# Performance work log

Hardware: AMD Instinct MI355X
Metric: run time of the kernel (lower is better)

## Reference

```python
import math
import jax, jax.numpy as jnp
from jax import lax
import numpy as np

D_MODEL = 2048
BATCH = 4
SEQ = 2048
DEPTH = 4
DEC_BATCH = 2
DEC_SEQ = 16384

GRID_W = 64
NA_HEADS = 16
NA_HEAD_DIM = 64
NA_WIDTH = NA_HEADS * NA_HEAD_DIM
NA_KH_MAX = 8
NA_KW = 16
LRU_WIDTH = 512
LRU_BLOCKS = 8
LRU_BLOCK_DIM = LRU_WIDTH // LRU_BLOCKS
LRU_CONV = 4
LRU_C = 8.0
S5_WIDTH = 512
S5_GROUP = 16
S5_GROUPS = S5_WIDTH // S5_GROUP
S5_STATE = 64
MIX_WIDTH = NA_WIDTH + LRU_WIDTH + S5_WIDTH
IN_WIDTH = 3 * NA_WIDTH + 2 * LRU_WIDTH + S5_WIDTH
D_FF = 4 * D_MODEL
EPS = 1e-6


def _rmsnorm(x, g):
    xf = x.astype(jnp.float32)
    y = xf * lax.rsqrt(jnp.mean(xf * xf, axis=-1, keepdims=True) + EPS)
    return (y * g.astype(jnp.float32)).astype(x.dtype)


def _neighbourhood_attention(q, k, v, rpb):
    b, t, _ = q.shape
    rows = t // GRID_W
    kh = min(NA_KH_MAX, rows)
    shp = (b, rows, GRID_W, NA_HEADS, NA_HEAD_DIM)
    q = q.reshape(shp) * (NA_HEAD_DIM ** -0.5)
    k = k.reshape(shp)
    v = v.reshape(shp)
    cols = np.arange(GRID_W)
    col_start = np.clip(cols - NA_KW // 2, 0, GRID_W - NA_KW)
    col_idx = col_start[:, None] + np.arange(NA_KW)[None, :]
    dc_idx = col_idx - cols[:, None] + (NA_KW - 1)
    bias_cols = rpb[:, :, dc_idx]

    def row_block(r):
        rs = jnp.clip(r - kh // 2, 0, rows - kh)
        k_rows = lax.dynamic_slice_in_dim(k, rs, kh, axis=1)
        v_rows = lax.dynamic_slice_in_dim(v, rs, kh, axis=1)
        k_win = k_rows[:, :, col_idx]
        v_win = v_rows[:, :, col_idx]
        q_r = lax.dynamic_index_in_dim(q, r, axis=1, keepdims=False)
        s = jnp.einsum('bwhd,bawkhd->bwhak', q_r, k_win).astype(jnp.float32)
        dr = rs + jnp.arange(kh) - r + (NA_KH_MAX - 1)
        bias = jnp.take(bias_cols, dr, axis=1)
        s = s + jnp.transpose(bias, (2, 0, 1, 3)).astype(jnp.float32)[None]
        p = jax.nn.softmax(s.reshape(b, GRID_W, NA_HEADS, kh * NA_KW), axis=-1)
        p = p.reshape(b, GRID_W, NA_HEADS, kh, NA_KW).astype(v.dtype)
        return jnp.einsum('bwhak,bawkhd->bwhd', p, v_win)

    out = lax.map(row_block, jnp.arange(rows))
    return jnp.transpose(out, (1, 0, 2, 3, 4)).reshape(b, t, NA_WIDTH)


def _linear_scan(a, u, reverse):
    def combine(e1, e2):
        a1, b1 = e1
        a2, b2 = e2
        return a1 * a2, a2 * b1 + b2
    return lax.associative_scan(combine, (a, u), reverse=reverse, axis=1)[1]


def _rglru_direction(xc, w_a, b_a, w_x, b_x, lam, reverse):
    bsz, t, _ = xc.shape
    xb = xc.reshape(bsz, t, LRU_BLOCKS, LRU_BLOCK_DIM)
    r = jax.nn.sigmoid(jnp.einsum('btnj,njk->btnk', xb, w_a).reshape(bsz, t, LRU_WIDTH) + b_a)
    i = jax.nn.sigmoid(jnp.einsum('btnj,njk->btnk', xb, w_x).reshape(bsz, t, LRU_WIDTH) + b_x)
    log_a = LRU_C * r.astype(jnp.float32) * jax.nn.log_sigmoid(lam.astype(jnp.float32))
    a = jnp.exp(log_a)
    mult = jnp.sqrt(-jnp.expm1(2.0 * log_a))
    u = mult * (i * xc).astype(jnp.float32)
    return _linear_scan(a, u, reverse)


def _rglru_branch(xr, gate, conv_w, conv_b, w_a, b_a, w_x, b_x, lam):
    t = xr.shape[1]
    left = LRU_CONV // 2
    xp = jnp.pad(xr, ((0, 0), (left, LRU_CONV - 1 - left), (0, 0)))
    xc = sum(xp[:, j:j + t] * conv_w[j] for j in range(LRU_CONV)) + conv_b
    h = (_rglru_direction(xc, w_a[0], b_a[0], w_x[0], b_x[0], lam[0], False)
         + _rglru_direction(xc, w_a[1], b_a[1], w_x[1], b_x[1], lam[1], True))
    return h.astype(xr.dtype) * jax.nn.gelu(gate)


def _s5_direction(u, a_re, a_im, log_dt, b_re, b_im, c_re, c_im, reverse):
    f32 = jnp.float32
    a_re = a_re.astype(f32)
    a_im = a_im.astype(f32)
    b_re = b_re.astype(f32)
    b_im = b_im.astype(f32)
    dt = jnp.exp(log_dt.astype(f32))[:, None]
    mag = jnp.exp(a_re * dt)
    lb_re = mag * jnp.cos(a_im * dt)
    lb_im = mag * jnp.sin(a_im * dt)
    den = a_re * a_re + a_im * a_im
    n_re = lb_re - 1.0
    n_im = lb_im
    co_re = (n_re * a_re + n_im * a_im) / den
    co_im = (n_im * a_re - n_re * a_im) / den
    bb_re = co_re[..., None] * b_re - co_im[..., None] * b_im
    bb_im = co_re[..., None] * b_im + co_im[..., None] * b_re
    in_re = jnp.einsum('btgh,gph->btgp', u, bb_re)
    in_im = jnp.einsum('btgh,gph->btgp', u, bb_im)
    ar = jnp.broadcast_to(lb_re, in_re.shape)
    ai = jnp.broadcast_to(lb_im, in_re.shape)

    def combine(e1, e2):
        ar1, ai1, br1, bi1 = e1
        ar2, ai2, br2, bi2 = e2
        return (ar1 * ar2 - ai1 * ai2, ar1 * ai2 + ai1 * ar2,
                ar2 * br1 - ai2 * bi1 + br2, ar2 * bi1 + ai2 * br1 + bi2)

    _, _, s_re, s_im = lax.associative_scan(combine, (ar, ai, in_re, in_im), reverse=reverse, axis=1)
    return (jnp.einsum('btgp,ghp->btgh', s_re, c_re.astype(f32))
            - jnp.einsum('btgp,ghp->btgh', s_im, c_im.astype(f32)))


def _s5_branch(xs, a_re, a_im, log_dt, b_re, b_im, c_re, c_im, d, w_glu, b_glu):
    bsz, t, _ = xs.shape
    xf = xs.astype(jnp.float32)
    u = xf.reshape(bsz, t, S5_GROUPS, S5_GROUP)
    y = (_s5_direction(u, a_re[0], a_im[0], log_dt[0], b_re[0], b_im[0], c_re[0], c_im[0], False)
         + _s5_direction(u, a_re[1], a_im[1], log_dt[1], b_re[1], b_im[1], c_re[1], c_im[1], True))
    y = y.reshape(bsz, t, S5_WIDTH) + d.astype(jnp.float32) * xf
    y = jax.nn.gelu(y).astype(xs.dtype)
    return y * jax.nn.sigmoid(y @ w_glu + b_glu)


def _mixer(h, w_in, na_rpb, lru_conv_w, lru_conv_b, lru_w_a, lru_b_a, lru_w_x, lru_b_x, lru_lambda,
           s5_a_re, s5_a_im, s5_log_dt, s5_b_re, s5_b_im, s5_c_re, s5_c_im, s5_d, s5_w_glu, s5_b_glu,
           g_out, w_out):
    z = h @ w_in
    q, k, v, xr, gate, xs = jnp.split(
        z, [NA_WIDTH, 2 * NA_WIDTH, 3 * NA_WIDTH, 3 * NA_WIDTH + LRU_WIDTH, 3 * NA_WIDTH + 2 * LRU_WIDTH], axis=-1)
    ya = _neighbourhood_attention(q, k, v, na_rpb)
    yb = _rglru_branch(xr, gate, lru_conv_w, lru_conv_b, lru_w_a, lru_b_a, lru_w_x, lru_b_x, lru_lambda)
    yc = _s5_branch(xs, s5_a_re, s5_a_im, s5_log_dt, s5_b_re, s5_b_im, s5_c_re, s5_c_im, s5_d, s5_w_glu, s5_b_glu)
    ga, gb, gc = jnp.split(g_out, [NA_WIDTH, NA_WIDTH + LRU_WIDTH])
    y = jnp.concatenate([_rmsnorm(ya, ga), _rmsnorm(yb, gb), _rmsnorm(yc, gc)], axis=-1)
    return y @ w_out


def _trunk(x, norm_mix_g, w_in, na_rpb, lru_conv_w, lru_conv_b, lru_w_a, lru_b_a, lru_w_x, lru_b_x,
           lru_lambda, s5_a_re, s5_a_im, s5_log_dt, s5_b_re, s5_b_im, s5_c_re, s5_c_im, s5_d, s5_w_glu,
           s5_b_glu, g_out, w_out, norm_mlp_g, w_mlp_up, w_mlp_down, final_g):
    for l in range(DEPTH):
        h = _rmsnorm(x, norm_mix_g[l])
        x = x + _mixer(h, w_in[l], na_rpb[l], lru_conv_w[l], lru_conv_b[l], lru_w_a[l], lru_b_a[l],
                       lru_w_x[l], lru_b_x[l], lru_lambda[l], s5_a_re[l], s5_a_im[l], s5_log_dt[l],
                       s5_b_re[l], s5_b_im[l], s5_c_re[l], s5_c_im[l], s5_d[l], s5_w_glu[l], s5_b_glu[l],
                       g_out[l], w_out[l])
        h = _rmsnorm(x, norm_mlp_g[l])
        x = x + jnp.square(jax.nn.relu(h @ w_mlp_up[l])) @ w_mlp_down[l]
    return _rmsnorm(x, final_g)


def setup_inputs(seed: int = 0) -> dict:
    key = jax.random.key(seed)
    ks = jax.random.split(key, 32)
    f32 = jnp.float32
    L = DEPTH

    def nrm(k, shape, scale):
        return jax.random.normal(k, shape, f32) * scale

    x_prompt = nrm(ks[0], (BATCH, SEQ, D_MODEL), 1.0)
    x_sample = nrm(ks[1], (DEC_BATCH, DEC_SEQ, D_MODEL), 1.0)
    norm_mix_g = 1.0 + nrm(ks[2], (L, D_MODEL), 0.02)
    w_in = nrm(ks[3], (L, D_MODEL, IN_WIDTH), D_MODEL ** -0.5)
    na_rpb = nrm(ks[4], (L, NA_HEADS, 2 * NA_KH_MAX - 1, 2 * NA_KW - 1), 0.1)
    lru_conv_w = nrm(ks[5], (L, LRU_CONV, LRU_WIDTH), LRU_CONV ** -0.5)
    lru_conv_b = nrm(ks[6], (L, LRU_WIDTH), 0.01)
    lru_w_a = nrm(ks[7], (L, 2, LRU_BLOCKS, LRU_BLOCK_DIM, LRU_BLOCK_DIM), LRU_BLOCK_DIM ** -0.5)
    lru_b_a = nrm(ks[8], (L, 2, LRU_WIDTH), 0.01)
    lru_w_x = nrm(ks[9], (L, 2, LRU_BLOCKS, LRU_BLOCK_DIM, LRU_BLOCK_DIM), LRU_BLOCK_DIM ** -0.5)
    lru_b_x = nrm(ks[10], (L, 2, LRU_WIDTH), 0.01)
    a_pow = jax.random.uniform(ks[11], (L, 2, LRU_WIDTH), f32, 0.9, 0.999)
    s_l = a_pow ** (1.0 / LRU_C)
    lru_lambda = jnp.log(s_l) - jnp.log1p(-s_l)
    n_idx = jnp.arange(S5_STATE, dtype=f32)
    s5_a_re = -0.5 + nrm(ks[12], (L, 2, S5_GROUPS, S5_STATE), 0.01)
    s5_a_im = math.pi * n_idx + nrm(ks[13], (L, 2, S5_GROUPS, S5_STATE), 0.01)
    s5_log_dt = jax.random.uniform(ks[14], (L, 2, S5_GROUPS), f32, math.log(1e-3), math.log(1e-1))
    s5_b_re = nrm(ks[15], (L, 2, S5_GROUPS, S5_STATE, S5_GROUP), (2 * S5_GROUP) ** -0.5)
    s5_b_im = nrm(ks[16], (L, 2, S5_GROUPS, S5_STATE, S5_GROUP), (2 * S5_GROUP) ** -0.5)
    s5_c_re = nrm(ks[17], (L, 2, S5_GROUPS, S5_GROUP, S5_STATE), (2 * S5_STATE) ** -0.5)
    s5_c_im = nrm(ks[18], (L, 2, S5_GROUPS, S5_GROUP, S5_STATE), (2 * S5_STATE) ** -0.5)
    s5_d = nrm(ks[19], (L, S5_WIDTH), 1.0)
    s5_w_glu = nrm(ks[20], (L, S5_WIDTH, S5_WIDTH), S5_WIDTH ** -0.5)
    s5_b_glu = nrm(ks[21], (L, S5_WIDTH), 0.01)
    g_out = 1.0 + nrm(ks[22], (L, MIX_WIDTH), 0.02)
    w_out = nrm(ks[23], (L, MIX_WIDTH, D_MODEL), MIX_WIDTH ** -0.5)
    norm_mlp_g = 1.0 + nrm(ks[24], (L, D_MODEL), 0.02)
    w_mlp_up = nrm(ks[25], (L, D_MODEL, D_FF), D_MODEL ** -0.5)
    w_mlp_down = nrm(ks[26], (L, D_FF, D_MODEL), D_FF ** -0.5)
    final_g = 1.0 + nrm(ks[27], (D_MODEL,), 0.02)
    return {'x_prompt': x_prompt, 'x_sample': x_sample, 'norm_mix_g': norm_mix_g, 'w_in': w_in,
            'na_rpb': na_rpb, 'lru_conv_w': lru_conv_w, 'lru_conv_b': lru_conv_b, 'lru_w_a': lru_w_a,
            'lru_b_a': lru_b_a, 'lru_w_x': lru_w_x, 'lru_b_x': lru_b_x, 'lru_lambda': lru_lambda,
            's5_a_re': s5_a_re, 's5_a_im': s5_a_im, 's5_log_dt': s5_log_dt, 's5_b_re': s5_b_re,
            's5_b_im': s5_b_im, 's5_c_re': s5_c_re, 's5_c_im': s5_c_im, 's5_d': s5_d,
            's5_w_glu': s5_w_glu, 's5_b_glu': s5_b_glu, 'g_out': g_out, 'w_out': w_out,
            'norm_mlp_g': norm_mlp_g, 'w_mlp_up': w_mlp_up, 'w_mlp_down': w_mlp_down, 'final_g': final_g}


def reference(x_prompt, x_sample, norm_mix_g, w_in, na_rpb, lru_conv_w, lru_conv_b, lru_w_a, lru_b_a,
              lru_w_x, lru_b_x, lru_lambda, s5_a_re, s5_a_im, s5_log_dt, s5_b_re, s5_b_im, s5_c_re,
              s5_c_im, s5_d, s5_w_glu, s5_b_glu, g_out, w_out, norm_mlp_g, w_mlp_up, w_mlp_down, final_g):
    weights = (norm_mix_g, w_in, na_rpb, lru_conv_w, lru_conv_b, lru_w_a, lru_b_a, lru_w_x, lru_b_x,
               lru_lambda, s5_a_re, s5_a_im, s5_log_dt, s5_b_re, s5_b_im, s5_c_re, s5_c_im, s5_d,
               s5_w_glu, s5_b_glu, g_out, w_out, norm_mlp_g, w_mlp_up, w_mlp_down, final_g)
    y_prompt = _trunk(x_prompt, *weights)
    y_sample = _trunk(x_sample, *weights)
    return (y_prompt, y_sample)
```

## Files before the change

kernel.hip:

```cpp
#include <hip/hip_runtime.h>
#include <cstdio>
#include <cstdint>
namespace pg8 {
#define PG8_LAS __attribute__((address_space(3)))
typedef unsigned short bf16_t;
typedef short bf16x8 __attribute__((ext_vector_type(8)));
typedef float f32x4 __attribute__((ext_vector_type(4)));
typedef unsigned u32x4 __attribute__((ext_vector_type(4)));
constexpr int BM = 256, BK = 64, HALF = 128, HTB = HALF * BK * 2  , STAGE_BYTES = 8 * HTB, NXCD = 8, WGM = 8;

__host__ __device__ __forceinline__ int lds_byte(int r, int c) { const int st = (r >> 4) * 2 + (c >> 5), rr = r & 15, cc = c & 31, ob = rr * 64 + cc * 2; return st * 1024 + (ob ^ (((ob >> 9) & 1) << 5)); }
__host__ __device__ __forceinline__ void stage_rc(int b, int& R, int& C) { const int st = b / 1024, sb = b % 1024, swz = sb ^ (((sb >> 9) & 1) << 5); R = (st >> 1) * 16 + swz / 64; C = (st & 1) * 32 + (swz % 64) / 2; }
__host__ __device__ __forceinline__ int perm32(int rho) { const int n = rho >> 4, i = rho & 15; return 8 * (i >> 2) + 4 * n + (i & 3); }

struct Unit { int pm, pn; };
struct Gemm { const bf16_t* A; const bf16_t* Bt; int M, N, K; };

struct StaticOrder {
    int nM, nN, nwg, G, c;
    __host__ __device__ void init(int M, int N, int G_, int c_) { nM = M / BM; nN = N / BM; nwg = nM * nN; G = G_; c = c_; }
    __host__ __device__ bool next(int i, Unit& u) const {
        const long L = (long)i * G + c; if (L >= nwg) return false;
        int wgid = (int)L; { const int q = nwg / NXCD, r = nwg % NXCD, xcd = wgid % NXCD, off = wgid / NXCD; wgid = (xcd < r ? xcd * (q + 1) : r * (q + 1) + (xcd - r) * q) + off; }
        const int nig = WGM * nN, gid = wgid / nig, fm = gid * WGM, gsz = (nM - fm) < WGM ? (nM - fm) : WGM;
        u.pm = fm + ((wgid % nig) % gsz); u.pn = (wgid % nig) / gsz; return true;
    }
    __device__ __forceinline__ void a_ready(const Unit&) const {}
    __device__ __forceinline__ void done(const Unit&) const {}
};
__device__ __forceinline__ unsigned cvt_pk_bf16(float lo, float hi) { unsigned r; asm volatile("v_cvt_pk_bf16_f32 %0, %1, %2" : "=v"(r) : "v"(lo), "v"(hi)); return r; }
template <int ACT> struct EpiBf16 {
    static constexpr bool PERM = true, AFTER_DRAIN = false, HAS_PRE = true;
    bf16_t* O; int ldc; const unsigned long long* SS; PG8_LAS float* tbl;
    template <class Sched> __device__ __forceinline__ void pre_all(const Sched& S, int tid) const {
        unsigned long long v[12]; Unit u;
#pragma unroll
        for (int i = 0; i < 12; ++i) { v[i] = 0ull; if (S.next(i, u)) v[i] = SS[u.pm * BM + (tid & 255)]; }
#pragma unroll
        for (int i = 0; i < 12; ++i) if (tid < 256 && S.next(i, u)) tbl[i * 256 + tid] = 1.f / sqrtf((float)v[i] * (1.f / 1048576.f / 2048.f) + 1e-6f);
    }
    __device__ __forceinline__ void operator()(const f32x4 (&acc)[2][2][4][2], const Unit& u, int wr, int wc, int fr, int fq, int slot) const {
        const int row0 = u.pm * BM + wr * 64 + fr; const int col0 = u.pn * BM + wc * 64 + 8 * fq;
        const unsigned ta = (unsigned)(size_t)(tbl + slot * 256 + wr * 64 + fr);
        float rs[2][4];
#pragma unroll
        for (int ai = 0; ai < 2; ++ai)
#pragma unroll
            for (int m = 0; m < 4; ++m) asm volatile("ds_read_b32 %0, %1 offset:%2" : "=v"(rs[ai][m]) : "v"(ta), "i"((ai * HALF + m * 16) * 4));
        asm volatile("s_waitcnt lgkmcnt(0)" : "+v"(rs[0][0]), "+v"(rs[0][1]), "+v"(rs[0][2]), "+v"(rs[0][3]), "+v"(rs[1][0]), "+v"(rs[1][1]), "+v"(rs[1][2]), "+v"(rs[1][3]));
#pragma unroll
        for (int ai = 0; ai < 2; ++ai)
#pragma unroll
            for (int m = 0; m < 4; ++m) { bf16_t* rowp = O + (size_t)(row0 + ai * HALF + m * 16) * ldc + col0; const float r = rs[ai][m];
#pragma unroll
                for (int bj = 0; bj < 2; ++bj) { f32x4 v0 = acc[ai][bj][m][0] * r, v1 = acc[ai][bj][m][1] * r;
                    if (ACT == 1) {
#pragma unroll
                        for (int j = 0; j < 4; ++j) { const float a = fmaxf(v0[j], 0.f), b = fmaxf(v1[j], 0.f); v0[j] = a * a; v1[j] = b * b; } }
                    u32x4 w; w.x = cvt_pk_bf16(v0[0], v0[1]); w.y = cvt_pk_bf16(v0[2], v0[3]); w.z = cvt_pk_bf16(v1[0], v1[1]); w.w = cvt_pk_bf16(v1[2], v1[3]);
                    *(u32x4*)(rowp + bj * 32) = w; } }
    }
};
struct EpiResid {
    static constexpr bool PERM = true, AFTER_DRAIN = false, HAS_PRE = false;
    const float* Xin0; const float* Xin1; int split; float* Xout; int ldc; bf16_t* XB; unsigned long long* SS;
    __device__ __forceinline__ void operator()(const f32x4 (&acc)[2][2][4][2], const Unit& u, int wr, int wc, int fr, int fq, int) const {
        const int row0 = u.pm * BM + wr * 64 + fr, col0 = u.pn * BM + wc * 64 + 8 * fq;
        const float* Xin = (u.pm * BM < split) ? Xin0 : Xin1 - (size_t)split * ldc;
#pragma unroll
        for (int am = 0; am < 4; ++am) { const int ai = am >> 1, m0 = (am & 1) * 2;
            f32x4 xf[2][2][2]; u32x4 xr[2][2];
            if (Xin0) {
#pragma unroll
                for (int mm = 0; mm < 2; ++mm) { const size_t ro = (size_t)(row0 + ai * HALF + (m0 + mm) * 16) * ldc + col0;
#pragma unroll
                    for (int bj = 0; bj < 2; ++bj) { xf[mm][bj][0] = *(const f32x4*)(Xin + ro + bj * 32); xf[mm][bj][1] = *(const f32x4*)(Xin + ro + bj * 32 + 4); } }
            } else {
#pragma unroll
                for (int mm = 0; mm < 2; ++mm)
#pragma unroll
                    for (int bj = 0; bj < 2; ++bj) xr[mm][bj] = *(const u32x4*)(XB + (size_t)(row0 + ai * HALF + (m0 + mm) * 16) * ldc + col0 + bj * 32);
            }
            asm volatile("" ::: "memory");
#pragma unroll
            for (int mm = 0; mm < 2; ++mm) { const int m = m0 + mm; const int row = row0 + ai * HALF + m * 16; const size_t ro = (size_t)row * ldc + col0; float ss = 0.f;
#pragma unroll
                for (int bj = 0; bj < 2; ++bj) { f32x4 x0, x1;
                    if (Xin0) { x0 = xf[mm][bj][0]; x1 = xf[mm][bj][1]; }
                    else { const u32x4 w = xr[mm][bj];
                        x0 = (f32x4){__uint_as_float(w.x << 16), __uint_as_float(w.x & 0xffff0000u), __uint_as_float(w.y << 16), __uint_as_float(w.y & 0xffff0000u)};
                        x1 = (f32x4){__uint_as_float(w.z << 16), __uint_as_float(w.z & 0xffff0000u), __uint_as_float(w.w << 16), __uint_as_float(w.w & 0xffff0000u)}; }
                    x0 = x0 + acc[ai][bj][m][0]; x1 = x1 + acc[ai][bj][m][1];
                    if (Xout) { *(f32x4*)(Xout + ro + bj * 32) = x0; *(f32x4*)(Xout + ro + bj * 32 + 4) = x1; }
                    else { u32x4 w; w.x = cvt_pk_bf16(x0[0], x0[1]); w.y = cvt_pk_bf16(x0[2], x0[3]); w.z = cvt_pk_bf16(x1[0], x1[1]); w.w = cvt_pk_bf16(x1[2], x1[3]); *(u32x4*)(XB + ro + bj * 32) = w;
#pragma unroll
                        for (int j = 0; j < 4; ++j) { const float lo = __uint_as_float(w[j] << 16), hi = __uint_as_float(w[j] & 0xffff0000u); ss += lo * lo + hi * hi; } } }
                if (!Xout) { ss += __shfl_xor(ss, 16); ss += __shfl_xor(ss, 32); if (fq == 0) atomicAdd(SS + row, (unsigned long long)(ss * 1048576.f + 0.5f)); } }
            asm volatile("" ::: "memory");
        }
    }
};
struct EpiGlu {
    static constexpr bool PERM = true, AFTER_DRAIN = false, HAS_PRE = false;
    const bf16_t* YG; bf16_t* Y; const float* bias; int ldy; int ycol0;
    __device__ __forceinline__ void operator()(const f32x4 (&acc)[2][2][4][2], const Unit& u, int wr, int wc, int fr, int fq, int) const {
        const int row0 = u.pm * BM + wr * 64 + fr; const int col0 = u.pn * BM + wc * 64 + 8 * fq;
        f32x4 bb[2][2];
#pragma unroll
        for (int bj = 0; bj < 2; ++bj) { bb[bj][0] = *(const f32x4*)(bias + col0 + bj * 32); bb[bj][1] = *(const f32x4*)(bias + col0 + bj * 32 + 4); }
#pragma unroll
        for (int ai = 0; ai < 2; ++ai) {
            u32x4 gl[4][2];
#pragma unroll
            for (int m = 0; m < 4; ++m)
#pragma unroll
                for (int bj = 0; bj < 2; ++bj) gl[m][bj] = *(const u32x4*)(YG + (size_t)(row0 + ai * HALF + m * 16) * 512 + col0 + bj * 32);
            asm volatile("" ::: "memory");
#pragma unroll
            for (int m = 0; m < 4; ++m) { const int row = row0 + ai * HALF + m * 16;
#pragma unroll
                for (int bj = 0; bj < 2; ++bj) { const int col = col0 + bj * 32; const u32x4 g = gl[m][bj];
                    const f32x4 v0 = acc[ai][bj][m][0] + bb[bj][0], v1 = acc[ai][bj][m][1] + bb[bj][1];
                    float o[8];
#pragma unroll
                    for (int j = 0; j < 4; ++j) { const unsigned gw0 = g[j >> 1], gw1 = g[2 + (j >> 1)];
                        const float y0 = __uint_as_float((j & 1) ? (gw0 & 0xffff0000u) : (gw0 << 16)), y1 = __uint_as_float((j & 1) ? (gw1 & 0xffff0000u) : (gw1 << 16));
                        o[j] = y0 * __builtin_amdgcn_rcpf(1.f + __expf(-v0[j])); o[4 + j] = y1 * __builtin_amdgcn_rcpf(1.f + __expf(-v1[j])); }
                    u32x4 w; w.x = cvt_pk_bf16(o[0], o[1]); w.y = cvt_pk_bf16(o[2], o[3]); w.z = cvt_pk_bf16(o[4], o[5]); w.w = cvt_pk_bf16(o[6], o[7]);
                    *(u32x4*)(Y + (size_t)row * ldy + ycol0 + col) = w; } }
            asm volatile("" ::: "memory");
        }
    }
};

template <class Epi, class Sched, bool ALIGN_EPI = false, bool SP2 = false>
__device__ __forceinline__ void gemm_phase(PG8_LAS unsigned char* lds, const Gemm g, const Sched& S, const Epi& E) {
    int tid_ = threadIdx.x; asm volatile("" : "+v"(tid_));
    const int tid = tid_, wid = __builtin_amdgcn_readfirstlane(tid >> 6), lane = tid & 63, wr = wid >> 2, wc = wid & 3, fr = lane & 15, fq = lane >> 4;
    const int K = g.K, nt = K / BK;
    unsigned voffA[2], voffB[2];
#pragma unroll
    for (int i = 0; i < 2; ++i) { int R, C; stage_rc(tid * 16 + i * 8192, R, C); const int Rb = Epi::PERM ? (64 * (R >> 5) + perm32(R & 31)) : R;
        voffA[i] = (unsigned)(R * K + C) * 2u; voffB[i] = (unsigned)(Rb * K + C) * 2u; }
    const size_t kstep = (size_t)(BK * 2);
    const size_t hstep = (size_t)HALF * K * 2;
    const size_t hstepB = Epi::PERM ? (size_t)32 * K * 2 : hstep;
    const size_t tstep = 2 * hstep;
    const unsigned ldsw = (unsigned)wid * 1024u;
    const int aoff = lds_byte(wr * 64 + fr, fq * 8), boff = lds_byte(wc * 32 + fr, fq * 8);
#define PG8_SA(b, h) (((b) * 2 + (h)) * HTB)
#define PG8_SB(b, h) ((4 + (b) * 2 + (h)) * HTB)
#define PG8_STAGE(bufoff, gbase, voff) do { _Pragma("unroll") for (int _i = 0; _i < 2; ++_i) \
        __builtin_amdgcn_global_load_lds((const unsigned*)((const char*)(gbase) + (voff)[_i]), (PG8_LAS unsigned*)(lds + (bufoff) + ldsw + _i * 8192), 16, 0, 0); } while (0)
#define PG8_LDA(dst, b, h) do { _Pragma("unroll") for (int m = 0; m < 4; ++m) _Pragma("unroll") for (int k = 0; k < 2; ++k) dst[m][k] = *(const PG8_LAS bf16x8*)(lds + PG8_SA(b, h) + aoff + m * 2048 + k * 1024); } while (0)
#define PG8_LDB(dst, b, h) do { _Pragma("unroll") for (int n = 0; n < 2; ++n) _Pragma("unroll") for (int k = 0; k < 2; ++k) dst[n][k] = *(const PG8_LAS bf16x8*)(lds + PG8_SB(b, h) + boff + n * 2048 + k * 1024); } while (0)
#define PG8_MMA(ai, bj, At, Bt) do { __builtin_amdgcn_s_setprio(1); _Pragma("unroll") for (int m = 0; m < 4; ++m) _Pragma("unroll") for (int n = 0; n < 2; ++n) _Pragma("unroll") for (int k = 0; k < 2; ++k) \
        acc[ai][bj][m][n] = __builtin_amdgcn_mfma_f32_16x16x32_bf16(Bt[n][k], At[m][k], acc[ai][bj][m][n], 0, 0, 0); __builtin_amdgcn_s_setprio(0); } while (0)
#define PG8_WAIT_V(n) asm volatile("s_waitcnt vmcnt(" #n ")" ::: "memory")
#define PG8_WAIT_L(n) asm volatile("s_waitcnt lgkmcnt(" #n ")" ::: "memory")
#define PG8_BAR __builtin_amdgcn_s_barrier()
#define PG8_SCHED __builtin_amdgcn_sched_barrier(0)
    Unit cur, nxt; int ui = 0;
    if (!S.next(0, cur)) return;
    if constexpr (Epi::HAS_PRE) E.pre_all(S, tid);
    f32x4 acc[2][2][4][2];
#pragma unroll
    for (int a = 0; a < 2; ++a)
#pragma unroll
        for (int b = 0; b < 2; ++b)
#pragma unroll
            for (int m = 0; m < 4; ++m)
#pragma unroll
                for (int n = 0; n < 2; ++n) acc[a][b][m][n] = (f32x4){0.f, 0.f, 0.f, 0.f};
    bf16x8 At[4][2], B0[2][2], B1[2][2];
    const char* cA = (const char*)g.A + (size_t)cur.pm * tstep; const char* cB = (const char*)g.Bt + (size_t)cur.pn * tstep;
    S.a_ready(cur);
    if constexpr (SP2) {
        PG8_STAGE(PG8_SB(0, 0), cB, voffB); PG8_STAGE(PG8_SB(0, 1), cB + hstepB, voffB); PG8_STAGE(PG8_SA(0, 0), cA, voffA); PG8_STAGE(PG8_SA(0, 1), cA + hstep, voffA);
        if (wr == 1) PG8_BAR;
        PG8_WAIT_V(2); PG8_BAR;
        PG8_STAGE(PG8_SB(1, 0), cB + kstep, voffB); PG8_STAGE(PG8_SA(1, 0), cA + kstep, voffA); PG8_STAGE(PG8_SB(1, 1), cB + hstepB + kstep, voffB);
        PG8_WAIT_V(6); PG8_BAR;
    } else {
        PG8_STAGE(PG8_SB(0, 0), cB, voffB); PG8_STAGE(PG8_SA(0, 0), cA, voffA); PG8_STAGE(PG8_SB(0, 1), cB + hstepB, voffB); PG8_STAGE(PG8_SA(0, 1), cA + hstep, voffA);
        if (wr == 1) PG8_BAR;
        PG8_WAIT_V(4); PG8_BAR;
        PG8_STAGE(PG8_SB(1, 0), cB + kstep, voffB); PG8_STAGE(PG8_SA(1, 0), cA + kstep, voffA); PG8_STAGE(PG8_SB(1, 1), cB + hstepB + kstep, voffB);
        PG8_WAIT_V(6); PG8_BAR;
    }
    for (;;) {
        const bool has_next = S.next(ui + 1, nxt);
        const char* nA = has_next ? (const char*)g.A + (size_t)nxt.pm * tstep : cA; const char* nB = has_next ? (const char*)g.Bt + (size_t)nxt.pn * tstep : cB;
        for (int t = 0; t < nt; t += 2) {
            const bool last = (t == nt - 2);
            const char* a1 = cA + (size_t)(t + 1) * kstep;
            const char* a2 = last ? nA : cA + (size_t)(t + 2) * kstep; const char* b2 = last ? nB : cB + (size_t)(t + 2) * kstep;
            const char* a3 = a2 + kstep; const char* b3 = b2 + kstep;
            if (last && has_next) S.a_ready(nxt);
            if constexpr (SP2) {
            PG8_LDB(B0, 0, 0); PG8_LDB(B1, 0, 1); PG8_SCHED; PG8_LDA(At, 0, 0); PG8_STAGE(PG8_SA(1, 1), a1 + hstep, voffA);
            PG8_WAIT_V(8); PG8_WAIT_L(0); PG8_BAR; PG8_MMA(0, 0, At, B0); PG8_MMA(0, 1, At, B1); PG8_BAR; PG8_SCHED;
            PG8_LDA(At, 0, 1); PG8_STAGE(PG8_SB(0, 0), b2, voffB); PG8_STAGE(PG8_SB(0, 1), b2 + hstepB, voffB); PG8_STAGE(PG8_SA(0, 0), a2, voffA);
            PG8_WAIT_V(8); PG8_WAIT_L(0); PG8_BAR; PG8_MMA(1, 0, At, B0); PG8_MMA(1, 1, At, B1); PG8_BAR; PG8_SCHED;
            PG8_LDB(B0, 1, 0); PG8_LDB(B1, 1, 1); PG8_SCHED; PG8_LDA(At, 1, 0); PG8_STAGE(PG8_SA(0, 1), a2 + hstep, voffA);
            PG8_WAIT_V(8); PG8_WAIT_L(0); PG8_BAR; PG8_MMA(0, 0, At, B0); PG8_MMA(0, 1, At, B1); PG8_BAR; PG8_SCHED;
            PG8_LDA(At, 1, 1); PG8_STAGE(PG8_SB(1, 0), b3, voffB); PG8_STAGE(PG8_SB(1, 1), b3 + hstepB, voffB); PG8_STAGE(PG8_SA(1, 0), a3, voffA);
            PG8_WAIT_V(8); PG8_WAIT_L(0); PG8_BAR; PG8_MMA(1, 0, At, B0); PG8_MMA(1, 1, At, B1); PG8_BAR; PG8_SCHED;
            } else {
            PG8_LDB(B0, 0, 0); PG8_SCHED; PG8_LDA(At, 0, 0); PG8_STAGE(PG8_SA(1, 1), a1 + hstep, voffA);
            PG8_WAIT_L(8); PG8_BAR; PG8_WAIT_L(0); PG8_MMA(0, 0, At, B0); PG8_BAR; PG8_SCHED;
            PG8_LDB(B1, 0, 1); PG8_STAGE(PG8_SB(0, 0), b2, voffB);
            PG8_BAR; PG8_WAIT_L(0); PG8_MMA(0, 1, At, B1); PG8_BAR;
            PG8_LDA(At, 0, 1); PG8_STAGE(PG8_SA(0, 0), a2, voffA);
            PG8_BAR; PG8_WAIT_L(0); PG8_MMA(1, 0, At, B0); PG8_BAR; PG8_SCHED;
            PG8_STAGE(PG8_SB(0, 1), b2 + hstepB, voffB);
            PG8_WAIT_V(6); PG8_BAR; PG8_MMA(1, 1, At, B1); PG8_BAR;
            PG8_LDB(B0, 1, 0); PG8_SCHED; PG8_LDA(At, 1, 0); PG8_STAGE(PG8_SA(0, 1), a2 + hstep, voffA);
            PG8_WAIT_L(8); PG8_BAR; PG8_WAIT_L(0); PG8_MMA(0, 0, At, B0); PG8_BAR; PG8_SCHED;
            PG8_LDB(B1, 1, 1); PG8_STAGE(PG8_SB(1, 0), b3, voffB);
            PG8_BAR; PG8_WAIT_L(0); PG8_MMA(0, 1, At, B1); PG8_BAR;
            PG8_LDA(At, 1, 1); PG8_STAGE(PG8_SA(1, 0), a3, voffA);
            PG8_BAR; PG8_WAIT_L(0); PG8_MMA(1, 0, At, B0); PG8_BAR; PG8_SCHED;
            PG8_STAGE(PG8_SB(1, 1), b3 + hstepB, voffB);
            PG8_WAIT_V(6); PG8_BAR; PG8_MMA(1, 1, At, B1); PG8_BAR;
            }
        }
        if constexpr (ALIGN_EPI) { if (wr == 0) PG8_BAR; }
        if constexpr (!Epi::AFTER_DRAIN) { E(acc, cur, wr, wc, fr, fq, ui); S.done(cur); }
        if (!has_next) break;
#pragma unroll
        for (int a = 0; a < 2; ++a)
#pragma unroll
            for (int b = 0; b < 2; ++b)
#pragma unroll
                for (int m = 0; m < 4; ++m)
#pragma unroll
                    for (int n = 0; n < 2; ++n) acc[a][b][m][n] = (f32x4){0.f, 0.f, 0.f, 0.f};
        cur = nxt; cA = nA; cB = nB; ++ui;
        if constexpr (ALIGN_EPI) { if (wr == 1) PG8_BAR; }
    }
    PG8_WAIT_V(0);
    if constexpr (!ALIGN_EPI) { if (wr == 0) PG8_BAR; }
    PG8_BAR;
    if constexpr (Epi::AFTER_DRAIN) { E.fused(acc, cur, wr, wc, fr, fq, lds, wid, lane); S.done(cur); }
#undef PG8_SA
#undef PG8_SB
#undef PG8_STAGE
#undef PG8_LDA
#undef PG8_LDB
#undef PG8_MMA
#undef PG8_WAIT_V
#undef PG8_WAIT_L
#undef PG8_BAR
#undef PG8_SCHED
}
}

#ifndef MK_ONE_LAUNCH
#define MK_ONE_LAUNCH 1
#endif
#ifndef PROBE_GN2
#define PROBE_GN2 0
#endif
#ifndef PROBE_FIN2
#define PROBE_FIN2 0
#endif
#ifndef PROBE_CAR2
#define PROBE_CAR2 0
#endif
#ifndef PROBE_BAR2
#define PROBE_BAR2 0
#endif
#ifndef PROBE_WIN2
#define PROBE_WIN2 0
#endif
#ifndef PROBE_GLU2
#define PROBE_GLU2 0
#endif
#ifndef PROBE_WOUT2
#define PROBE_WOUT2 0
#endif
#ifndef PROBE_DN2
#define PROBE_DN2 0
#endif
#ifndef PROBE_UP2
#define PROBE_UP2 0
#endif
#ifndef PROBE_PRO2
#define PROBE_PRO2 0
#endif
#ifndef PROBE_NA2
#define PROBE_NA2 0
#endif
#ifndef PROBE_SCAN2
#define PROBE_SCAN2 0
#endif
constexpr int NWAVES = 8, NTHR = 512;
constexpr int DM = 2048, NTOK = 40960, ZW = 4608, DFF = 8192, DEPTH = 4;
constexpr int ZK = 1024, ZV = 2048, ZXR = 3072, ZGT = 3584, ZXS = 4096;
constexpr int MLPC = 8192, NMLPC = NTOK / MLPC;
constexpr int LCH = 32, NLCH = NTOK / LCH;
constexpr int SCH = 64, NSCH = NTOK / SCH;
constexpr float EPS = 1e-6f;
constexpr int PH_PER_LAYER = 14, NPHASE = DEPTH * PH_PER_LAYER + 1;

constexpr size_t MiB = 1u << 20;
constexpr size_t WS_CTL = 0, CTL_ZERO_BYTES = 2 * MiB;
constexpr size_t WS_SS = 65536;
constexpr size_t WS_WIN = 2 * MiB, WS_WOUT = 20 * MiB, WS_WUP = 28 * MiB, WS_WDN = 60 * MiB, WS_WGLU = 92 * MiB;
constexpr size_t WS_TLB = 93 * MiB;
constexpr size_t WS_TBB = 93 * MiB + 65536;
constexpr size_t WS_H = 96 * MiB;
constexpr size_t WS_Z = 256 * MiB;
constexpr size_t WS_Y = 616 * MiB;
constexpr size_t WS_YG = 776 * MiB;
constexpr size_t WS_HF = 816 * MiB;
constexpr size_t WS_TBBF = 94 * MiB;
constexpr size_t WS_TCF = 94 * MiB + 524288;
constexpr size_t WS_TWF = 95 * MiB;
constexpr size_t WS_LAGG = 896 * MiB;
constexpr size_t WS_LCIN = 906 * MiB;
constexpr size_t WS_SEND = 912 * MiB;
constexpr size_t WS_SCIN = 932 * MiB;
constexpr size_t WS_SSQ = 952 * MiB, SSQ_BYTES = (size_t)DEPTH * 2 * NTOK * 8;
constexpr size_t WS_END = 956 * MiB;
constexpr int CW_BAR = 4096;

constexpr int RING_OFF = 0, RING_BYTES = 131072;
constexpr int XTRA_OFF = RING_BYTES, XTRA_BYTES = 12288;
constexpr int LDSCTL_OFF = 163840 - 1024, MISC_OFF = LDSCTL_OFF + 320;
constexpr int LDS_BYTES = 163840;
static_assert(MISC_OFF + 128 <= LDS_BYTES, "LDS map");

#define GAS __attribute__((address_space(1)))
#define LAS __attribute__((address_space(3)))
typedef unsigned short bf16;
typedef unsigned v4u __attribute__((ext_vector_type(4)));
typedef unsigned v2u __attribute__((ext_vector_type(2)));
typedef float f32x4 __attribute__((ext_vector_type(4)));
typedef float f32x2 __attribute__((ext_vector_type(2)));
#define LDS_WAIT() asm volatile("s_waitcnt lgkmcnt(0)" ::: "memory")
#define VM_WAIT() asm volatile("s_waitcnt vmcnt(0)" ::: "memory")
__device__ __forceinline__ unsigned f2bf(float f) { unsigned u = __builtin_bit_cast(unsigned, f); return (u + 0x7fffu + ((u >> 16) & 1u)) >> 16; }
typedef __bf16 bf16x2_t __attribute__((ext_vector_type(2)));
__device__ __forceinline__ unsigned pk2(float lo, float hi) { const f32x2 v = {lo, hi}; return __builtin_bit_cast(unsigned, __builtin_convertvector(v, bf16x2_t)); }
__device__ __forceinline__ unsigned pk2s(float lo, float hi) { return f2bf(lo) | (f2bf(hi) << 16); }
__device__ __forceinline__ float frcp(float x) { return __builtin_amdgcn_rcpf(x); }
__device__ __forceinline__ float fsqrt_(float x) { return __builtin_amdgcn_sqrtf(x); }
__device__ __forceinline__ float bf2f(unsigned b) { return __builtin_bit_cast(float, b << 16); }
__device__ __forceinline__ float bflo(unsigned w) { return __builtin_bit_cast(float, w << 16); }
__device__ __forceinline__ float bfhi(unsigned w) { return __builtin_bit_cast(float, w & 0xffff0000u); }
__device__ __forceinline__ float wave_sum(float v) {
#pragma unroll
    for (int o = 1; o < 64; o <<= 1) v += __shfl_xor(v, o);
    return v;
}
__device__ __forceinline__ float wave_max(float v) {
#pragma unroll
    for (int o = 1; o < 64; o <<= 1) v = fmaxf(v, __shfl_xor(v, o));
    return v;
}
__device__ __forceinline__ float sigmoidf_(float x) { return frcp(1.f + __expf(-x)); }
__device__ __forceinline__ float gelu_tanh(float x) { const float y = 0.7978845608028654f * (x + 0.044715f * x * x * x); const float e = __expf(2.f * y); return x - x * frcp(e + 1.f); }
__device__ __forceinline__ void seq_of(int tok, int& s0, int& T) { if (tok < 8192) { s0 = tok & ~2047; T = 2048; } else { s0 = 8192 + ((tok - 8192) & ~16383); T = 16384; } }

#define XB_TMO      128
#define XB_XCNT(j)  (256  + 64 * (j))
#define XB_XSUB(j)  (1280 + 64 * (j))
#define XB_XGEN(j)  (2304 + 64 * (j))
#define XB_TOP      3328
#define XB_TOPGEN   3392
#define XCD_BAR_WORDS 3456
#define XB_SPIN_CAP (1u << 18)

__device__ __forceinline__ unsigned xb_ld(unsigned* p)              { return __hip_atomic_load(p, __ATOMIC_RELAXED, __HIP_MEMORY_SCOPE_AGENT); }
__device__ __forceinline__ unsigned xb_add(unsigned* p, unsigned v) { return __hip_atomic_fetch_add(p, v, __ATOMIC_RELAXED, __HIP_MEMORY_SCOPE_AGENT); }
__device__ __forceinline__ unsigned xb_xcc_id() { return (unsigned)__builtin_amdgcn_s_getreg((3 << 11) | 20) & 0xFu; }
#define XB_SPIN(cond, bar) do { unsigned _sp = 0; while (cond) { __builtin_amdgcn_s_sleep(1); \
    if ((++_sp & 255u) == 0u) { if (xb_ld(&(bar)[XB_TMO])) break; if (_sp > XB_SPIN_CAP) { atomicAdd(&(bar)[XB_TMO], 1u); break; } } } } while (0)

struct XcdBarrier {
    unsigned* bar; unsigned x;
    volatile LAS unsigned* st;
};

__device__ __forceinline__ XcdBarrier xcd_barrier_post(unsigned* bar, volatile LAS unsigned* st) {
    XcdBarrier b; b.bar = bar; b.x = xb_xcc_id(); b.st = st;
    if (threadIdx.x == 0) (void)xb_add(&bar[XB_XCNT(b.x)], 1u);
    return b;
}
__device__ __forceinline__ void xcd_barrier_complete(unsigned* bar, unsigned x, unsigned& nloc, unsigned& nx) {
    const unsigned G = gridDim.x * gridDim.y * gridDim.z;
    unsigned sum, cnt, mine, sp = 0u;
    for (;;) {
        sum = 0u; cnt = 0u; mine = 0u;
#pragma unroll
        for (unsigned j = 0; j < 16; ++j) { const unsigned c = xb_ld(&bar[XB_XCNT(j)]); sum += c; cnt += (c > 0u) ? 1u : 0u; mine = (j == x) ? c : mine; }
        if (sum == G) break;
        __builtin_amdgcn_s_sleep(1);
        if ((++sp & 255u) == 0u) { if (xb_ld(&bar[XB_TMO])) break; if (sp > XB_SPIN_CAP) { atomicAdd(&bar[XB_TMO], 1u); break; } }
    }
    nloc = mine > 0u ? mine : 1u; nx = cnt > 0u ? cnt : 1u;
}

__device__ __forceinline__ void xcd_barrier(const XcdBarrier& b) {
    asm volatile("s_waitcnt vmcnt(0)" ::: "memory");
    __syncthreads();
    if (threadIdx.x == 0) {
        unsigned* bar = b.bar;
        __builtin_amdgcn_s_waitcnt(0);
        unsigned nloc = b.st[0], nx = b.st[1];
        if (nloc == 0u) { xcd_barrier_complete(bar, b.x, nloc, nx); b.st[0] = nloc; b.st[1] = nx; }
        const unsigned old = xb_add(&bar[XB_XSUB(b.x)], 1u);
        const unsigned gen = old / nloc;
        if (old + 1u == (gen + 1u) * nloc) {
            __builtin_amdgcn_fence(__ATOMIC_RELEASE, "agent");
            asm volatile("s_waitcnt vmcnt(0)" ::: "memory");
            const unsigned og = xb_add(&bar[XB_TOP], 1u);
            const unsigned tg = og / nx;
            if (og + 1u == (tg + 1u) * nx) xb_add(&bar[XB_TOPGEN], 1u);
            else XB_SPIN(xb_ld(&bar[XB_TOPGEN]) == tg, bar);
            __builtin_amdgcn_fence(__ATOMIC_ACQUIRE, "agent");
            xb_add(&bar[XB_XGEN(b.x)], 1u);
            asm volatile("s_waitcnt vmcnt(0)" ::: "memory");
        } else {
            XB_SPIN(xb_ld(&bar[XB_XGEN(b.x)]) == gen, bar);
            __builtin_amdgcn_fence(__ATOMIC_ACQUIRE, "agent");
            asm volatile("s_waitcnt vmcnt(0)" ::: "memory");
        }
    }
    __syncthreads();
}


struct Args { const float* in[28]; float* out; unsigned char* ws; int ph_lo, ph_hi; };
struct Frame {
    LAS unsigned char* lds; unsigned char* ldsg;
    int tid, lane, wave, vcu, G;
};
enum { I_XP = 0, I_XS, I_NMG, I_WIN, I_RPB, I_CW, I_CB, I_LWA, I_LBA, I_LWX, I_LBX, I_LAM, I_ARE, I_AIM, I_LDT, I_BRE, I_BIM, I_CRE, I_CIM, I_SD, I_WGLU, I_BGLU, I_GOUT, I_WOUT, I_NLG, I_WUP, I_WDN, I_FING };

__device__ __forceinline__ void transpose_item(const float* W, int K, int N, bf16* WT, LAS float* scr, int item, int lane, const float* gk) {
    const int nblk = N / 32, kb = item / nblk, nb = item % nblk, k0 = 64 * kb, n0 = 32 * nb;
    float wv[32];
#pragma unroll
    for (int i = 0; i < 32; ++i) wv[i] = W[(size_t)(k0 + 2 * i + (lane >> 5)) * N + n0 + (lane & 31)];
    if (gk) {
#pragma unroll
        for (int i = 0; i < 32; ++i) wv[i] *= gk[k0 + 2 * i + (lane >> 5)]; }
#pragma unroll
    for (int i = 0; i < 32; ++i) scr[(2 * i + (lane >> 5)) * 33 + (lane & 31)] = wv[i];
    LDS_WAIT();
    const int c = lane & 7;
#pragma unroll
    for (int j = 0; j < 4; ++j) { const int n = (lane >> 3) + 8 * j; const LAS float* s = scr + (8 * c) * 33 + n;
        v4u o; o.x = pk2(s[0 * 33], s[1 * 33]); o.y = pk2(s[2 * 33], s[3 * 33]); o.z = pk2(s[4 * 33], s[5 * 33]); o.w = pk2(s[6 * 33], s[7 * 33]);
        *(v4u*)(WT + (size_t)(n0 + n) * K + k0 + 8 * c) = o; }
    LDS_WAIT();
}

__device__ __forceinline__ void xb_row(const float* xrow, bf16* orow, unsigned long long* ss, int lane) {
    const f32x4* xr = (const f32x4*)xrow + lane; f32x4 v[8]; float s = 0.f;
#pragma unroll
    for (int j = 0; j < 8; ++j) { v[j] = xr[64 * j]; s += (v[j].x * v[j].x + v[j].y * v[j].y) + (v[j].z * v[j].z + v[j].w * v[j].w); }
    s = wave_sum(s); if (lane == 0) *ss = (unsigned long long)(s * 1048576.f + 0.5f);
    v2u* o8 = (v2u*)orow + lane;
#pragma unroll
    for (int j = 0; j < 8; ++j) { v2u o; o.x = pk2(v[j].x, v[j].y); o.y = pk2(v[j].z, v[j].w); o8[64 * j] = o; }
}

__device__ __forceinline__ void norm_row_bf16(const float* xrow, const float* g, bf16* orow, int lane) {
    const f32x4* xr = (const f32x4*)xrow + lane; const f32x4* gr = (const f32x4*)g + lane;
    f32x4 v[8]; float s = 0.f;
#pragma unroll
    for (int j = 0; j < 8; ++j) { v[j] = xr[64 * j]; s += (v[j].x * v[j].x + v[j].y * v[j].y) + (v[j].z * v[j].z + v[j].w * v[j].w); }
    const float rstd = 1.f / sqrtf(wave_sum(s) * (1.f / DM) + EPS);
    v2u* o8 = (v2u*)orow + lane;
#pragma unroll
    for (int j = 0; j < 8; ++j) { const f32x4 gg = gr[64 * j]; v2u o; o.x = pk2(v[j].x * rstd * gg.x, v[j].y * rstd * gg.y); o.y = pk2(v[j].z * rstd * gg.z, v[j].w * rstd * gg.w); o8[64 * j] = o; }
}
__device__ __forceinline__ const float* x_row(const Args& a, int l, int row) {
    if (l == 0) return row < 8192 ? a.in[I_XP] + (size_t)row * DM : a.in[I_XS] + (size_t)(row - 8192) * DM;
    return a.out + (size_t)row * DM;
}

__device__ __forceinline__ void ph_prologue(const Args& a, const Frame& F, int l) {
    int tid = threadIdx.x; asm volatile("" : "+v"(tid)); int lane = tid & 63; (void)lane;
    LAS float* scr = (LAS float*)(F.lds + RING_OFF + F.wave * 16384);
    const int gw = F.vcu * NWAVES + F.wave, NGW = F.G * NWAVES;
    constexpr int I_IN = (DM / 64) * (ZW / 32), I_OUT = (DM / 64) * (DM / 32), I_UP = (DM / 64) * (DFF / 32), I_DN = (DFF / 64) * (DM / 32), I_GL = (512 / 64) * (512 / 32);
    constexpr int NITEMS = I_IN + I_OUT + I_UP + I_DN + I_GL;
    unsigned char* ws = a.ws;
    for (int it = gw; it < NITEMS; it += NGW) {
        int r = it;
        if (r < I_IN) { transpose_item(a.in[I_WIN] + (size_t)l * DM * ZW, DM, ZW, (bf16*)(ws + WS_WIN), scr, r, lane, a.in[I_NMG] + (size_t)l * DM); continue; } r -= I_IN;
        if (r < I_OUT) { transpose_item(a.in[I_WOUT] + (size_t)l * DM * DM, DM, DM, (bf16*)(ws + WS_WOUT), scr, r, lane, nullptr); continue; } r -= I_OUT;
        if (r < I_UP) { transpose_item(a.in[I_WUP] + (size_t)l * DM * DFF, DM, DFF, (bf16*)(ws + WS_WUP), scr, r, lane, a.in[I_NLG] + (size_t)l * DM); continue; } r -= I_UP;
        if (r < I_DN) { transpose_item(a.in[I_WDN] + (size_t)l * DFF * DM, DFF, DM, (bf16*)(ws + WS_WDN), scr, r, lane, nullptr); continue; } r -= I_DN;
        transpose_item(a.in[I_WGLU] + (size_t)l * 512 * 512, 512, 512, (bf16*)(ws + WS_WGLU), scr, r, lane, nullptr);
    }
    { const int gt = F.vcu * NTHR + tid;
      if (gt < 4096) {
        const int dir = gt >> 11, g = (gt >> 6) & 31, p = gt & 63; const size_t ix = ((size_t)(l * 2 + dir) * 32 + g) * 64 + p;
        const double are = (double)a.in[I_ARE][ix], aim = (double)a.in[I_AIM][ix]; const double ldt = (double)a.in[I_LDT][(l * 2 + dir) * 32 + g];
        double e = 1.0; { const double x8 = ldt * 0.125; for (int n = 20; n >= 1; --n) e = 1.0 + e * x8 / (double)n; e = e * e; e = e * e; e = e * e; }
        const double dt = e;
        double mag = 1.0; { const double x = are * dt; for (int n = 14; n >= 1; --n) mag = 1.0 + mag * x / (double)n; }
        const double th = aim * dt; const double kq = __builtin_rint(th * 0.15915494309189535); const double r = th - kq * 6.283185307179586476925;
        const double r2 = r * r; double c = 1.0, s = 1.0;
        for (int n = 15; n >= 1; --n) { c = 1.0 - c * r2 / (double)((2 * n - 1) * (2 * n)); s = 1.0 - s * r2 / (double)((2 * n) * (2 * n + 1)); }
        s *= r;
        const double lbr = mag * c, lbi = mag * s, den = are * are + aim * aim, nre = lbr - 1.0, nim = lbi;
        const double cor = (nre * are + nim * aim) / den, coi = (nim * are - nre * aim) / den;
        float* tlb = (float*)(ws + WS_TLB) + (size_t)gt * 2; tlb[0] = (float)lbr; tlb[1] = (float)lbi;
        float* tbb = (float*)(ws + WS_TBB) + (size_t)gt * 32; const float* bre = a.in[I_BRE] + ix * 16; const float* bim = a.in[I_BIM] + ix * 16;
        bf16* bbf = (bf16*)(ws + WS_TBBF);
        for (int h = 0; h < 16; ++h) { const double br = (double)bre[h], bi = (double)bim[h]; const float vr = (float)(cor * br - coi * bi), vi = (float)(cor * bi + coi * br); tbb[h] = vr; tbb[16 + h] = vi;
            const int n = p & 15, gk0 = h >> 3, j = h & 7;
            const unsigned hr = f2bf(vr), hi_ = f2bf(vi); const unsigned lr = f2bf(vr - bf2f(hr)), li = f2bf(vi - bf2f(hi_));
            const size_t fr = ((size_t)((dir * 32 + g) * 8 + (p >> 4)) * 64) * 8, fi = ((size_t)((dir * 32 + g) * 8 + 4 + (p >> 4)) * 64) * 8;
            bbf[fr + (size_t)(n + 16 * gk0) * 8 + j] = (bf16)hr; bbf[fr + (size_t)(n + 16 * (gk0 + 2)) * 8 + j] = (bf16)lr;
            bbf[fi + (size_t)(n + 16 * gk0) * 8 + j] = (bf16)hi_; bbf[fi + (size_t)(n + 16 * (gk0 + 2)) * 8 + j] = (bf16)li; }
      } else if (gt < 4096 + 16384) {
        const int e = gt - 4096, lane_ = e & 63, ks = (e >> 6) & 3, g = (e >> 8) & 31, dir = e >> 13; const int h = lane_ & 15, gk = lane_ >> 4;
        const float* cre = a.in[I_CRE] + (((size_t)(l * 2 + dir) * 32 + g) * 16 + h) * 64; const float* cim = a.in[I_CIM] + (((size_t)(l * 2 + dir) * 32 + g) * 16 + h) * 64;
        bf16* cf = (bf16*)(ws + WS_TCF) + (size_t)e * 8;
        for (int j = 0; j < 8; ++j) { const int P = 16 * (j >> 1) + 4 * ks + gk; cf[j] = (bf16)f2bf((j & 1) ? -cim[P] : cre[P]); }
      } else if (gt >= 20480 && gt < 20480 + 16384) {
        const int e = gt - 20480, lane_ = e & 63, ks = (e >> 6) & 1, cb = (e >> 7) & 3, mat = (e >> 9) & 1, nb = (e >> 10) & 7, dir = e >> 13; const int n = lane_ & 15, gk = lane_ >> 4;
        const float* W = a.in[mat ? I_LWX : I_LWA] + ((size_t)(l * 2 + dir) * 8 + nb) * 4096 + (size_t)(32 * ks + 8 * gk) * 64 + 16 * cb + n;
        bf16* wf = (bf16*)(ws + WS_TWF) + (size_t)e * 8;
        for (int j = 0; j < 8; ++j) wf[j] = (bf16)f2bf(W[j * 64]);
      } }
    if (l == 0) { bf16* XB = (bf16*)(ws + WS_H); unsigned long long* SS = (unsigned long long*)(ws + WS_SSQ);
        for (int m0 = gw; m0 < NTOK; m0 += 2 * NGW) {
            f32x4 v[2][8];
#pragma unroll
            for (int r = 0; r < 2; ++r) { const int m = m0 + r * NGW; const f32x4* xr = (const f32x4*)x_row(a, 0, m < NTOK ? m : m0) + lane;
#pragma unroll
                for (int j = 0; j < 8; ++j) v[r][j] = xr[64 * j]; }
#pragma unroll
            for (int r = 0; r < 2; ++r) { const int m = m0 + r * NGW; float sq = 0.f;
#pragma unroll
                for (int j = 0; j < 8; ++j) sq += (v[r][j].x * v[r][j].x + v[r][j].y * v[r][j].y) + (v[r][j].z * v[r][j].z + v[r][j].w * v[r][j].w);
                sq = wave_sum(sq);
                if (m < NTOK) { if (lane == 0) SS[m] = (unsigned long long)(sq * 1048576.f + 0.5f);
                    v2u* o8 = (v2u*)(XB + (size_t)m * DM) + lane;
#pragma unroll
                    for (int j = 0; j < 8; ++j) { v2u o; o.x = pk2(v[r][j].x, v[r][j].y); o.y = pk2(v[r][j].z, v[r][j].w); o8[64 * j] = o; } } } } }
}

__device__ __forceinline__ void ph_na_simple(const Args& a, const Frame& F, int l) {
    int tid = threadIdx.x; asm volatile("" : "+v"(tid)); int lane = tid & 63; (void)lane;
    const bf16* Z = (const bf16*)(a.ws + WS_Z); bf16* Y = (bf16*)(a.ws + WS_Y);
    const float* rpb = a.in[I_RPB] + (size_t)l * 16 * 15 * 31;
    float* qs = (float*)(F.ldsg + RING_OFF) + F.wave * 64;
    const long U = (long)NTOK * 16; const long u0 = U * F.vcu / F.G, u1 = U * (F.vcu + 1) / F.G;
    for (long u = u0 + F.wave; u < u1; u += NWAVES) {
        const int tok = (int)(u >> 4), h = (int)(u & 15);
        int s0, T; seq_of(tok, s0, T); const int pos = tok - s0, r = pos >> 6, c = pos & 63, R = T >> 6;
        const int rs = min(max(r - 4, 0), R - 8), cs = min(max(c - 8, 0), 48);
        LDS_WAIT();
        qs[lane] = bf2f(Z[(size_t)tok * ZW + h * 64 + lane]);
        LDS_WAIT();
        float sc[2];
#pragma unroll
        for (int i = 0; i < 2; ++i) {
            const int kk = lane + 64 * i, krow = rs + (kk >> 4), kcol = cs + (kk & 15); const int ktok = s0 + krow * 64 + kcol;
            const v4u* kp = (const v4u*)(Z + (size_t)ktok * ZW + ZK + h * 64);
            float d = 0.f;
#pragma unroll
            for (int j = 0; j < 8; ++j) { const v4u w = kp[j]; const f32x4 q0 = *(const f32x4*)(qs + 8 * j), q1 = *(const f32x4*)(qs + 8 * j + 4);
                d += bflo(w.x) * q0.x + bfhi(w.x) * q0.y + bflo(w.y) * q0.z + bfhi(w.y) * q0.w + bflo(w.z) * q1.x + bfhi(w.z) * q1.y + bflo(w.w) * q1.z + bfhi(w.w) * q1.w; }
            sc[i] = d * 0.125f + rpb[(h * 15 + (krow - r + 7)) * 31 + (kcol - c + 15)];
        }
        const float m = wave_max(fmaxf(sc[0], sc[1])); const float p0 = __expf(sc[0] - m), p1 = __expf(sc[1] - m); const float sum = wave_sum(p0 + p1);
        float acc = 0.f;
        for (int kk = 0; kk < 128; ++kk) {
            const float p = __shfl(kk < 64 ? p0 : p1, kk & 63);
            const int krow = rs + (kk >> 4), kcol = cs + (kk & 15); const int vtok = s0 + krow * 64 + kcol;
            acc += p * bf2f(Z[(size_t)vtok * ZW + ZV + h * 64 + lane]);
        }
        Y[(size_t)tok * DM + h * 64 + lane] = (bf16)f2bf(acc / sum);
    }
}

typedef short s16x4_t __attribute__((ext_vector_type(4)));
__device__ __forceinline__ pg8::bf16x8 v_tr_pair(const LAS unsigned char* p) {
    const s16x4_t lo = __builtin_amdgcn_ds_read_tr16_b64_v4i16((LAS s16x4_t*)p), hi = __builtin_amdgcn_ds_read_tr16_b64_v4i16((LAS s16x4_t*)(p + 512));
    return __builtin_shufflevector(lo, hi, 0, 1, 2, 3, 4, 5, 6, 7);
}
__device__ __forceinline__ void glds16_asm(const void* gsrc, unsigned lds_dst) {
    unsigned keep;
    asm volatile("s_mov_b32 %0, m0\n\ts_mov_b32 m0, %2\n\ts_nop 0\n\tglobal_load_lds_dwordx4 %1, off\n\ts_mov_b32 m0, %0" : "=&s"(keep) : "v"(gsrc), "s"(lds_dst) : "memory");
}
__device__ __forceinline__ void ph_na_mfma(const Args& a, const Frame& F, int l) {
    int tid = threadIdx.x; asm volatile("" : "+v"(tid)); int lane = tid & 63; (void)lane;
    const bf16* Z = (const bf16*)(a.ws + WS_Z); bf16* Y = (bf16*)(a.ws + WS_Y);
    constexpr int KR = 0, VR = 73728, BIAS = 147456, MRG = 149504;
    LAS unsigned char* L = F.lds;
    const int w = F.wave, qt = w & 3, half = w >> 2, q = lane & 15, g = lane >> 4;
    const int c0 = 16 * qt, kc0 = (qt == 0) ? 0 : (qt == 1 ? 8 : (qt == 2 ? 24 : 32)), c = c0 + q, cs = min(max(c - 8, 0), 48);
    const int NIT = (NTOK / 64) * 16; const int i0 = (int)((long)NIT * F.vcu / F.G), i1 = (int)((long)NIT * (F.vcu + 1) / F.G);
#define NA_ITEM(it_, s0_, R_, h_, r_) do { if ((it_) < 2048) { const int _col = (it_) >> 5; r_ = (it_) & 31; R_ = 32; s0_ = (_col >> 4) * 2048; h_ = _col & 15; } \
        else { const int _j = (it_) - 2048, _col = _j >> 8; r_ = _j & 255; R_ = 256; s0_ = 8192 + (_col >> 4) * 16384; h_ = _col & 15; } } while (0)
#define NA_SWZ(col_) (((((col_) >> 3) & 3) << 1) | (((col_) >> 1) & 1))
#define NA_ROW_DMA(zoff_, row_, slotbase_) do { \
        _Pragma("unroll") for (int _j = 0; _j < 2; ++_j) { const int _col = c0 + 8 * _j + (lane >> 3); \
            const bf16* _gp = Z + (size_t)(s0 + (row_) * 64 + _col) * ZW + (zoff_) + h * 64 + (((lane & 7) ^ NA_SWZ(_col)) * 8); \
            glds16_asm(_gp, (unsigned)(size_t)(L + (slotbase_) + (c0 + 8 * _j) * 128)); } } while (0)
#define NA_BAR() asm volatile("s_barrier" ::: "memory")
    pg8::bf16x8 qn0, qn1;
    { int s0, R, h, r; NA_ITEM(i0, s0, R, h, r); const bf16* qp = Z + (size_t)(s0 + r * 64 + c) * ZW + h * 64 + 8 * g; qn0 = *(const pg8::bf16x8*)qp; qn1 = *(const pg8::bf16x8*)(qp + 32); }
    v2u st0, st1, st2, st3; bf16* stp = Y;
    st0 = st1 = st2 = st3 = (v2u){0u, 0u};
    int it = i0;
    while (it < i1) {
        int s0, R, h, r0; NA_ITEM(it, s0, R, h, r0);
        const int m = min(R - r0, i1 - it);
        {
            const int rs = min(max(r0 - 4, 0), R - 8);
#pragma unroll
            for (int i = 0; i < 16; ++i) { const int id = w * 16 + i, t = id >> 6, ri = (id >> 3) & 7, j8 = id & 7, row = rs + ri;
                const int colw = 8 * j8 + (lane >> 3);
                const bf16* gp = Z + (size_t)(s0 + row * 64 + colw) * ZW + (t ? ZV : ZK) + h * 64 + (((lane & 7) ^ NA_SWZ(colw)) * 8);
                glds16_asm(gp, (unsigned)(size_t)(L + (t ? VR : KR) + (row % 9) * 8192 + j8 * 1024)); }
            if (tid < 465) ((LAS float*)(L + BIAS))[tid] = a.in[I_RPB][((size_t)l * 16 + h) * 465 + tid];
            VM_WAIT(); LDS_WAIT();
            __syncthreads();
        }
        if (half == 1) NA_BAR();
        for (int j = 0; j < m; ++j) {
            const int r = r0 + j, rs = min(max(r - 4, 0), R - 8);
            pg8::bf16x8 qf0 = qn0, qf1 = qn1;
            asm volatile("" : "+v"(qf0), "+v"(qf1) :: "memory");
            if (half == 1 && j > 0) { *(v2u*)(stp) = st0; *(v2u*)(stp + 16) = st1; *(v2u*)(stp + 32) = st2; *(v2u*)(stp + 48) = st3; }
            if (it + j + 1 < i1) {
                int s0n, Rn, hn, rn; NA_ITEM(it + j + 1, s0n, Rn, hn, rn);
                if (half == 0 && j + 1 < m) { const int rsn = min(max(rn - 4, 0), Rn - 8); if (rsn > rs) { NA_ROW_DMA(ZK, rsn + 7, KR + ((rsn + 7) % 9) * 8192); NA_ROW_DMA(ZV, rsn + 7, VR + ((rsn + 7) % 9) * 8192); } }
                const bf16* qp = Z + (size_t)(s0n + rn * 64 + c) * ZW + hn * 64 + 8 * g; qn0 = *(const pg8::bf16x8*)qp; qn1 = *(const pg8::bf16x8*)(qp + 32);
            }
            const int tokrow0 = s0 + r * 64;
            f32x4 sc[4][2];
            pg8::bf16x8 kf[4][2][2];
#pragma unroll
            for (int kk = 0; kk < 4; ++kk) { const int row = rs + 4 * half + kk; const LAS unsigned char* kb = L + KR + (row % 9) * 8192;
#pragma unroll
                for (int blk = 0; blk < 2; ++blk) { const int col = kc0 + 8 * (q >> 2) + 4 * blk + (q & 3); const int sw = NA_SWZ(col);
                    kf[kk][blk][0] = *(const LAS pg8::bf16x8*)(kb + col * 128 + ((g ^ sw) * 16)); kf[kk][blk][1] = *(const LAS pg8::bf16x8*)(kb + col * 128 + (((4 + g) ^ sw) * 16)); } }
            const LAS float* bh = (const LAS float*)(L + BIAS) + (rs + 4 * half - r + 7) * 31;
            float bv[4][2][4];
#pragma unroll
            for (int blk = 0; blk < 2; ++blk)
#pragma unroll
                for (int rg = 0; rg < 4; ++rg) { const int dc = min(max(kc0 + 8 * g + 4 * blk + rg - c + 15, 0), 30);
#pragma unroll
                    for (int kk = 0; kk < 4; ++kk) bv[kk][blk][rg] = bh[kk * 31 + dc]; }
            __builtin_amdgcn_sched_barrier(0);
#pragma unroll
            for (int kk = 0; kk < 4; ++kk)
#pragma unroll
                for (int blk = 0; blk < 2; ++blk) sc[kk][blk] = __builtin_amdgcn_mfma_f32_16x16x32_bf16(kf[kk][blk][0], qf0, (f32x4){0.f, 0.f, 0.f, 0.f}, 0, 0, 0);
#pragma unroll
            for (int kk = 0; kk < 4; ++kk)
#pragma unroll
                for (int blk = 0; blk < 2; ++blk) sc[kk][blk] = __builtin_amdgcn_mfma_f32_16x16x32_bf16(kf[kk][blk][1], qf1, sc[kk][blk], 0, 0, 0);
            __builtin_amdgcn_sched_barrier(0);
            float mx = -INFINITY;
#pragma unroll
            for (int kk = 0; kk < 4; ++kk)
#pragma unroll
                for (int blk = 0; blk < 2; ++blk)
#pragma unroll
                    for (int rg = 0; rg < 4; ++rg) { const int col = kc0 + 8 * g + 4 * blk + rg; const bool valid = (unsigned)(col - cs) < 16u;
                        const float s = valid ? sc[kk][blk][rg] * 0.125f + bv[kk][blk][rg] : -INFINITY; sc[kk][blk][rg] = s; mx = fmaxf(mx, s); }
            mx = fmaxf(mx, __shfl_xor(mx, 16)); mx = fmaxf(mx, __shfl_xor(mx, 32));
            LDS_WAIT();
            __syncthreads();
            pg8::bf16x8 vfr[4][4];
#pragma unroll
            for (int kk = 0; kk < 4; ++kk) { const int row = rs + 4 * half + kk;
                const int colv = kc0 + 8 * g + ((lane & 15) >> 2), sw0 = NA_SWZ(colv), sw1 = NA_SWZ(colv + 4), pq = lane & 3;
                const LAS unsigned char* vb0 = L + VR + (row % 9) * 8192 + colv * 128 + (pq & 1) * 8; const LAS unsigned char* vb1 = vb0 + 512;
#pragma unroll
                for (int db = 0; db < 4; ++db) { const int ch = 2 * db + (pq >> 1);
                    const s16x4_t lo = __builtin_amdgcn_ds_read_tr16_b64_v4i16((LAS s16x4_t*)(vb0 + ((ch ^ sw0) * 16))), hi = __builtin_amdgcn_ds_read_tr16_b64_v4i16((LAS s16x4_t*)(vb1 + ((ch ^ sw1) * 16)));
                    vfr[kk][db] = __builtin_shufflevector(lo, hi, 0, 1, 2, 3, 4, 5, 6, 7); } }
            __builtin_amdgcn_sched_barrier(0);
            float sum = 0.f; pg8::bf16x8 pf[4];
#pragma unroll
            for (int kk = 0; kk < 4; ++kk) { float p[8];
#pragma unroll
                for (int blk = 0; blk < 2; ++blk)
#pragma unroll
                    for (int rg = 0; rg < 4; ++rg) { const float e = __expf(sc[kk][blk][rg] - mx); p[4 * blk + rg] = e; sum += e; }
                v4u wv; wv.x = pk2(p[0], p[1]); wv.y = pk2(p[2], p[3]); wv.z = pk2(p[4], p[5]); wv.w = pk2(p[6], p[7]); pf[kk] = __builtin_bit_cast(pg8::bf16x8, wv); }
            sum += __shfl_xor(sum, 16); sum += __shfl_xor(sum, 32);
            f32x4 o[4];
#pragma unroll
            for (int db = 0; db < 4; ++db) o[db] = (f32x4){0.f, 0.f, 0.f, 0.f};
#pragma unroll
            for (int kk = 0; kk < 4; ++kk)
#pragma unroll
                for (int db = 0; db < 4; ++db) o[db] = __builtin_amdgcn_mfma_f32_16x16x32_bf16(vfr[kk][db], pf[kk], o[db], 0, 0, 0);
            LAS unsigned char* mg = L + MRG + (qt * 64 + lane) * 48;
            if (half == 0) {
                v4u w0, w1; w0.x = pk2(o[0][0], o[0][1]); w0.y = pk2(o[0][2], o[0][3]); w0.z = pk2(o[1][0], o[1][1]); w0.w = pk2(o[1][2], o[1][3]);
                w1.x = pk2(o[2][0], o[2][1]); w1.y = pk2(o[2][2], o[2][3]); w1.z = pk2(o[3][0], o[3][1]); w1.w = pk2(o[3][2], o[3][3]);
                *(LAS v4u*)mg = w0; *(LAS v4u*)(mg + 16) = w1; *(LAS f32x2*)(mg + 32) = (f32x2){mx, sum};
                VM_WAIT();
            } else {
                const v4u w0 = *(const LAS v4u*)mg, w1 = *(const LAS v4u*)(mg + 16); const f32x2 ml = *(const LAS f32x2*)(mg + 32);
                const float mm = fmaxf(mx, ml.x), a0 = __expf(mx - mm), a1 = __expf(ml.x - mm); const float inv = frcp(sum * a0 + ml.y * a1);
                const float sa = a0 * inv, sb = a1 * inv;
                stp = Y + (size_t)(tokrow0 + c) * DM + h * 64 + 4 * g;
                st0.x = pk2(o[0][0] * sa + bflo(w0.x) * sb, o[0][1] * sa + bfhi(w0.x) * sb); st0.y = pk2(o[0][2] * sa + bflo(w0.y) * sb, o[0][3] * sa + bfhi(w0.y) * sb);
                st1.x = pk2(o[1][0] * sa + bflo(w0.z) * sb, o[1][1] * sa + bfhi(w0.z) * sb); st1.y = pk2(o[1][2] * sa + bflo(w0.w) * sb, o[1][3] * sa + bfhi(w0.w) * sb);
                st2.x = pk2(o[2][0] * sa + bflo(w1.x) * sb, o[2][1] * sa + bfhi(w1.x) * sb); st2.y = pk2(o[2][2] * sa + bflo(w1.y) * sb, o[2][3] * sa + bfhi(w1.y) * sb);
                st3.x = pk2(o[3][0] * sa + bflo(w1.z) * sb, o[3][1] * sa + bfhi(w1.z) * sb); st3.y = pk2(o[3][2] * sa + bflo(w1.w) * sb, o[3][3] * sa + bfhi(w1.w) * sb);
            }
            LDS_WAIT();
            __syncthreads();
        }
        if (half == 1) { *(v2u*)(stp) = st0; *(v2u*)(stp + 16) = st1; *(v2u*)(stp + 32) = st2; *(v2u*)(stp + 48) = st3; }
        if (half == 0) NA_BAR();
        it += m;
    }
#undef NA_BAR
#undef NA_ROW_DMA
#undef NA_SWZ
#undef NA_ITEM
    VM_WAIT(); LDS_WAIT();
    __syncthreads();
}

template <int MODE> __device__ __forceinline__ void ph_lru_simple(const Args& a, const Frame& F, int l) {
    int tid = threadIdx.x; asm volatile("" : "+v"(tid)); int lane = tid & 63; (void)lane;
    const bf16* Z = (const bf16*)(a.ws + WS_Z); bf16* Y = (bf16*)(a.ws + WS_Y); float* HF = (float*)(a.ws + WS_HF);
    float* agg = (float*)(a.ws + WS_LAGG); const float* cin = (const float*)(a.ws + WS_LCIN);
    float* xc = (float*)(F.ldsg + RING_OFF);
    const int c = tid, n = c >> 6, k = c & 63;
    float cw[4];
#pragma unroll
    for (int j = 0; j < 4; ++j) cw[j] = a.in[I_CW][((size_t)l * 4 + j) * 512 + c];
    const float cb = a.in[I_CB][(size_t)l * 512 + c];
    for (int ch = F.vcu; ch < NLCH; ch += F.G) {
        const int tok0 = ch * LCH; int s0, T; seq_of(tok0, s0, T); const int s1 = s0 + T;
        __syncthreads();
        for (int t = 0; t < LCH; ++t) { const int tok = tok0 + t; float v = cb;
#pragma unroll
            for (int j = 0; j < 4; ++j) { const int tt = tok + j - 2; if (tt >= s0 && tt < s1) v += cw[j] * bf2f(Z[(size_t)tt * ZW + ZXR + c]); }
            xc[t * 512 + c] = v; }
        __syncthreads();
        for (int dir = 0; dir < 2; ++dir) {
            float wa[64], wx[64];
            const float* pwa = a.in[I_LWA] + ((size_t)(l * 2 + dir) * 8 + n) * 4096 + k; const float* pwx = a.in[I_LWX] + ((size_t)(l * 2 + dir) * 8 + n) * 4096 + k;
#pragma unroll
            for (int j = 0; j < 64; ++j) { wa[j] = pwa[j * 64]; wx[j] = pwx[j * 64]; }
            const float ba = a.in[I_LBA][(size_t)(l * 2 + dir) * 512 + c], bx = a.in[I_LBX][(size_t)(l * 2 + dir) * 512 + c];
            const float lam = a.in[I_LAM][(size_t)(l * 2 + dir) * 512 + c]; const float ls8 = -8.f * log1pf(__expf(-lam));
            float h = MODE ? cin[((size_t)ch * 2 + dir) * 512 + c] : 0.f, P = 1.f;
            for (int st = 0; st < LCH; ++st) {
                const int t = dir ? (LCH - 1 - st) : st; const float* xr = xc + t * 512 + n * 64;
                float pa = ba, px = bx;
#pragma unroll
                for (int j = 0; j < 64; j += 4) { const f32x4 x4 = *(const f32x4*)(xr + j);
                    pa += x4.x * wa[j] + x4.y * wa[j + 1] + x4.z * wa[j + 2] + x4.w * wa[j + 3]; px += x4.x * wx[j] + x4.y * wx[j + 1] + x4.z * wx[j + 2] + x4.w * wx[j + 3]; }
                const float rr = sigmoidf_(pa), ii = sigmoidf_(px), loga = ls8 * rr, av = __expf(loga), mult = sqrtf(fmaxf(-expm1f(2.f * loga), 0.f));
                const float uu = mult * ii * xc[t * 512 + c];
                h = av * h + uu; P *= av;
                if (MODE) { const size_t tok = (size_t)(tok0 + t);
                    if (dir == 0) HF[tok * 512 + c] = h;
                    else { const float gt = bf2f(Z[tok * ZW + ZGT + c]); Y[tok * DM + 1024 + c] = (bf16)f2bf((HF[tok * 512 + c] + h) * gelu_tanh(gt)); } }
            }
            if (!MODE) { float* ag = agg + (((size_t)ch * 2 + dir) * 512 + c) * 2; ag[0] = P; ag[1] = h; }
        }
    }
}

template <int MODE> __device__ __forceinline__ void ph_s5_simple(const Args& a, const Frame& F, int l) {
    int tid = threadIdx.x; asm volatile("" : "+v"(tid)); int lane = tid & 63; (void)lane;
    const bf16* Z = (const bf16*)(a.ws + WS_Z); bf16* YG = (bf16*)(a.ws + WS_YG);
    float* E = (float*)(a.ws + WS_SEND); const float* CIN = (const float*)(a.ws + WS_SCIN);
    const float* TLB = (const float*)(a.ws + WS_TLB); const float* TBB = (const float*)(a.ws + WS_TBB);
    float* Sst = (float*)(F.ldsg + RING_OFF + F.wave * 16384);
    float* Yf = Sst + 2048;
    float* Ub = (float*)(F.ldsg + XTRA_OFF + F.wave * 1024);
    const int gw = F.vcu * NWAVES + F.wave, NGW = F.G * NWAVES;
    for (int u = gw; u < NSCH * 32; u += NGW) {
        const int ch = u >> 5, g = u & 31, tok0 = ch * SCH;
        for (int dir = 0; dir < 2; ++dir) {
            const int dg = dir * 32 + g;
            const float lbr = TLB[((size_t)dg * 64 + lane) * 2], lbi = TLB[((size_t)dg * 64 + lane) * 2 + 1];
            float bbr[16], bbi[16];
            { const f32x4* tb = (const f32x4*)(TBB + ((size_t)dg * 64 + lane) * 32);
#pragma unroll
              for (int q = 0; q < 4; ++q) { const f32x4 x = tb[q], y = tb[4 + q]; bbr[4 * q] = x.x; bbr[4 * q + 1] = x.y; bbr[4 * q + 2] = x.z; bbr[4 * q + 3] = x.w; bbi[4 * q] = y.x; bbi[4 * q + 1] = y.y; bbi[4 * q + 2] = y.z; bbi[4 * q + 3] = y.w; } }
            float cr[64], ci[64];
            if (MODE) { const int h = lane & 15; const f32x4* pr = (const f32x4*)(a.in[I_CRE] + (((size_t)(l * 2 + dir) * 32 + g) * 16 + h) * 64); const f32x4* pi = (const f32x4*)(a.in[I_CIM] + (((size_t)(l * 2 + dir) * 32 + g) * 16 + h) * 64);
#pragma unroll
              for (int q = 0; q < 16; ++q) { const f32x4 x = pr[q], y = pi[q]; cr[4 * q] = x.x; cr[4 * q + 1] = x.y; cr[4 * q + 2] = x.z; cr[4 * q + 3] = x.w; ci[4 * q] = y.x; ci[4 * q + 1] = y.y; ci[4 * q + 2] = y.z; ci[4 * q + 3] = y.w; } }
            float sr = 0.f, si = 0.f;
            if (MODE) { const float* cp = CIN + ((((size_t)ch * 2 + dir) * 32 + g) * 64 + lane) * 2; sr = cp[0]; si = cp[1]; }
            for (int b = 0; b < SCH / 16; ++b) {
                { const int tt = lane >> 2, hq = lane & 3; const int tl = dir ? (SCH - 1 - (16 * b + tt)) : (16 * b + tt);
                  const v2u w = *(const v2u*)(Z + (size_t)(tok0 + tl) * ZW + ZXS + g * 16 + hq * 4);
                  LDS_WAIT();
                  *(f32x4*)(Ub + tt * 16 + hq * 4) = (f32x4){bflo(w.x), bfhi(w.x), bflo(w.y), bfhi(w.y)};
                  LDS_WAIT(); }
                for (int tt = 0; tt < 16; ++tt) {
                    const f32x4 u0 = *(const f32x4*)(Ub + tt * 16), u1 = *(const f32x4*)(Ub + tt * 16 + 4), u2 = *(const f32x4*)(Ub + tt * 16 + 8), u3 = *(const f32x4*)(Ub + tt * 16 + 12);
                    float ir = u0.x * bbr[0] + u0.y * bbr[1] + u0.z * bbr[2] + u0.w * bbr[3] + u1.x * bbr[4] + u1.y * bbr[5] + u1.z * bbr[6] + u1.w * bbr[7]
                             + u2.x * bbr[8] + u2.y * bbr[9] + u2.z * bbr[10] + u2.w * bbr[11] + u3.x * bbr[12] + u3.y * bbr[13] + u3.z * bbr[14] + u3.w * bbr[15];
                    float ii = u0.x * bbi[0] + u0.y * bbi[1] + u0.z * bbi[2] + u0.w * bbi[3] + u1.x * bbi[4] + u1.y * bbi[5] + u1.z * bbi[6] + u1.w * bbi[7]
                             + u2.x * bbi[8] + u2.y * bbi[9] + u2.z * bbi[10] + u2.w * bbi[11] + u3.x * bbi[12] + u3.y * bbi[13] + u3.z * bbi[14] + u3.w * bbi[15];
                    const float nr = lbr * sr - lbi * si + ir, ni = lbr * si + lbi * sr + ii; sr = nr; si = ni;
                    if (MODE) { Sst[(tt * 64 + lane) * 2] = sr; Sst[(tt * 64 + lane) * 2 + 1] = si; }
                }
                if (MODE) {
                    LDS_WAIT();
                    const int h = lane & 15, tq = lane >> 4;
#pragma unroll
                    for (int j = 0; j < 4; ++j) { const int slot = tq * 4 + j; const float* sp = Sst + slot * 128; float y = 0.f;
#pragma unroll
                        for (int p = 0; p < 64; p += 2) { const f32x4 s4 = *(const f32x4*)(sp + 2 * p); y += s4.x * cr[p] - s4.y * ci[p] + s4.z * cr[p + 1] - s4.w * ci[p + 1]; }
                        const int tl = dir ? (SCH - 1 - (16 * b + slot)) : (16 * b + slot);
                        if (dir == 0) Yf[tl * 16 + h] = y; else Yf[tl * 16 + h] += y; }
                    LDS_WAIT();
                }
            }
            if (!MODE) { float* ep = E + ((((size_t)ch * 2 + dir) * 32 + g) * 64 + lane) * 2; ep[0] = sr; ep[1] = si; }
        }
        if (MODE) {
            LDS_WAIT();
            for (int i = 0; i < 32; ++i) { const int idx = lane + 64 * i, tl = idx >> 4, h = idx & 15; const size_t tok = (size_t)(tok0 + tl);
                const float xs = bf2f(Z[tok * ZW + ZXS + g * 16 + h]); const float y = Yf[tl * 16 + h] + a.in[I_SD][(size_t)l * 512 + g * 16 + h] * xs;
                YG[tok * 512 + g * 16 + h] = (bf16)f2bf(gelu_tanh(y)); }
            LDS_WAIT();
        }
    }
}

template <int MODE, int DIR> __device__ __forceinline__ void s5_dir(const Args& a, int l, int lane, int tok0, int gr, LAS unsigned char* st, bf16* yf) {
    const bf16* Z = (const bf16*)(a.ws + WS_Z); bf16* YG = (bf16*)(a.ws + WS_YG);
    float* E = (float*)(a.ws + WS_SEND); const float* CIN = (const float*)(a.ws + WS_SCIN); const float* TLB = (const float*)(a.ws + WS_TLB);
    const int n = lane & 15, g = lane >> 4, dg = DIR * 32 + gr, ch = tok0 / SCH + g;
    pg8::bf16x8 bbf[8], cf[4];
    { const pg8::bf16x8* bp = (const pg8::bf16x8*)(a.ws + WS_TBBF) + (size_t)dg * 8 * 64 + lane;
#pragma unroll
      for (int c = 0; c < 8; ++c) bbf[c] = bp[c * 64]; }
    if (MODE) { const pg8::bf16x8* cp = (const pg8::bf16x8*)(a.ws + WS_TCF) + (size_t)dg * 4 * 64 + lane;
#pragma unroll
      for (int c = 0; c < 4; ++c) cf[c] = cp[c * 64]; }
    float lbr[4], lbi[4], sr[4], si[4];
#pragma unroll
    for (int cb = 0; cb < 4; ++cb) { const size_t ix = ((size_t)dg * 64 + 16 * cb + n) * 2; lbr[cb] = TLB[ix]; lbi[cb] = TLB[ix + 1];
        if (MODE) { const size_t cx = ((((size_t)ch * 2 + DIR) * 32 + gr) * 64 + 16 * cb + n) * 2; sr[cb] = CIN[cx]; si[cb] = CIN[cx + 1]; } else { sr[cb] = 0.f; si[cb] = 0.f; } }
    const float dsk = MODE ? a.in[I_SD][(size_t)l * 512 + 16 * gr + n] : 0.f;
    const bf16* ua = Z + (size_t)(tok0 + (n >> 2) * SCH + (n & 3)) * ZW + ZXS + 16 * gr + 8 * (g & 1);
    bf16* yo = YG + (size_t)(tok0 + g * SCH) * 512 + 16 * gr + n;
    const bf16* xo = Z + (size_t)(tok0 + g * SCH) * ZW + ZXS + 16 * gr + n;
    constexpr int NST = SCH / 4, T0 = DIR ? (SCH - 4) : 0, DT = DIR ? -4 : 4;
    pg8::bf16x8 un = *(const pg8::bf16x8*)(ua + (size_t)T0 * ZW);
    unsigned short ygn[4], xsn[4];
    if (MODE && DIR) {
        VM_WAIT();
#pragma unroll
        for (int rg = 0; rg < 4; ++rg) { ygn[rg] = yf[((T0 >> 2) * 4 + rg) * 64 + lane]; xsn[rg] = xo[(size_t)(T0 + rg) * ZW]; } }
#pragma unroll 1
    for (int step = 0; step < NST; ++step) {
        const int t4 = T0 + DT * step;
        const pg8::bf16x8 u8 = un; unsigned short ygc[4], xsc[4];
        if (MODE && DIR) {
#pragma unroll
            for (int rg = 0; rg < 4; ++rg) { ygc[rg] = ygn[rg]; xsc[rg] = xsn[rg]; } }
        if (step + 1 < NST) { un = *(const pg8::bf16x8*)(ua + (size_t)(t4 + DT) * ZW);
            if (MODE && DIR) {
#pragma unroll
                for (int rg = 0; rg < 4; ++rg) { ygn[rg] = yf[(((t4 + DT) >> 2) * 4 + rg) * 64 + lane]; xsn[rg] = xo[(size_t)(t4 + DT + rg) * ZW]; } } }
        f32x4 in[8];
#pragma unroll
        for (int c = 0; c < 8; ++c) in[c] = __builtin_amdgcn_mfma_f32_16x16x32_bf16(u8, bbf[c], (f32x4){0.f, 0.f, 0.f, 0.f}, 0, 0, 0);
        float str[4][4], sti[4][4];
#pragma unroll
        for (int rr = 0; rr < 4; ++rr) { const int rg = DIR ? 3 - rr : rr;
#pragma unroll
            for (int cb = 0; cb < 4; ++cb) { const float nr = lbr[cb] * sr[cb] - lbi[cb] * si[cb] + in[cb][rg], ni = lbr[cb] * si[cb] + lbi[cb] * sr[cb] + in[4 + cb][rg];
                sr[cb] = nr; si[cb] = ni; str[cb][rg] = nr; sti[cb][rg] = ni; } }
        if (MODE) {
#pragma unroll
            for (int rg = 0; rg < 4; ++rg) { v4u w; w.x = pk2s(str[0][rg], sti[0][rg]); w.y = pk2s(str[1][rg], sti[1][rg]); w.z = pk2s(str[2][rg], sti[2][rg]); w.w = pk2s(str[3][rg], sti[3][rg]);
                *(LAS v4u*)(st + (4 * g + rg) * 272 + n * 16) = w; asm volatile("s_nop 1" ::: "memory"); }
            LDS_WAIT();
            f32x4 y = (f32x4){0.f, 0.f, 0.f, 0.f};
#pragma unroll
            for (int ks = 0; ks < 4; ++ks) { const pg8::bf16x8 sf = *(const LAS pg8::bf16x8*)(st + n * 272 + ks * 64 + g * 16); y = __builtin_amdgcn_mfma_f32_16x16x32_bf16(sf, cf[ks], y, 0, 0, 0); }
            LDS_WAIT();
#pragma unroll
            for (int rg = 0; rg < 4; ++rg) {
                if (DIR == 0) yf[((t4 >> 2) * 4 + rg) * 64 + lane] = (bf16)f2bf(y[rg]);
                else { const float v = y[rg] + bf2f(ygc[rg]) + dsk * bf2f(xsc[rg]); yo[(size_t)(t4 + rg) * 512] = (bf16)f2bf(gelu_tanh(v)); } }
        }
    }
    if (!MODE) {
#pragma unroll
        for (int cb = 0; cb < 4; ++cb) { const size_t cx = ((((size_t)ch * 2 + DIR) * 32 + gr) * 64 + 16 * cb + n) * 2; E[cx] = sr[cb]; E[cx + 1] = si[cb]; } }
}

template <int MODE, int DIR> __device__ __forceinline__ void lru_dir(const Args& a, int l, int lane, int tok0, int nb, int half, const LAS unsigned char* xt, bf16* hf) {
    const bf16* Z = (const bf16*)(a.ws + WS_Z); bf16* Y = (bf16*)(a.ws + WS_Y);
    float* agg = (float*)(a.ws + WS_LAGG); const float* cin = (const float*)(a.ws + WS_LCIN);
    const int n = lane & 15, g = lane >> 4, ch = tok0 / LCH + g;
    pg8::bf16x8 wa[2][2], wx[2][2];
    { const pg8::bf16x8* wp = (const pg8::bf16x8*)(a.ws + WS_TWF) + (size_t)((DIR * 8 + nb) * 2) * 4 * 2 * 64 + lane;
#pragma unroll
      for (int c2 = 0; c2 < 2; ++c2)
#pragma unroll
          for (int ks = 0; ks < 2; ++ks) { wa[c2][ks] = wp[((2 * half + c2) * 2 + ks) * 64]; wx[c2][ks] = wp[(8 + (2 * half + c2) * 2 + ks) * 64]; } }
    pg8::bf16x8 idn[2];
#pragma unroll
    for (int hf = 0; hf < 2; ++hf) { v4u w;
#pragma unroll
        for (int jj = 0; jj < 4; ++jj) { const int k0 = 8 * g + 2 * jj; w[jj] = ((k0 == 16 * hf + n) ? 0x3f80u : 0u) | ((k0 + 1 == 16 * hf + n) ? 0x3f800000u : 0u); }
        idn[hf] = __builtin_bit_cast(pg8::bf16x8, w); }
    float ba[2], bx[2], ls8[2], h[2], P[2];
    const int cch = 64 * nb + 32 * half + n;
#pragma unroll
    for (int c2 = 0; c2 < 2; ++c2) { const int c = cch + 16 * c2; const size_t ix = (size_t)(l * 2 + DIR) * 512 + c;
        ba[c2] = a.in[I_LBA][ix]; bx[c2] = a.in[I_LBX][ix]; ls8[c2] = -8.f * log1pf(__expf(-a.in[I_LAM][ix]));
        h[c2] = MODE ? cin[((size_t)ch * 2 + DIR) * 512 + c] : 0.f; P[c2] = 1.f; }
    const LAS unsigned char* xa = xt + ((n >> 2) * LCH + (n & 3)) * 128 + g * 16;
    bf16* yo = Y + (size_t)(tok0 + g * LCH) * DM + 1024 + cch;
    const bf16* go = Z + (size_t)(tok0 + g * LCH) * ZW + ZGT + cch;
    constexpr int NST = LCH / 4, T0 = DIR ? (LCH - 4) : 0, DT = DIR ? -4 : 4;
    unsigned short yn[2][4], gn[2][4];
    if (MODE && DIR) {
        VM_WAIT();
#pragma unroll
        for (int rg = 0; rg < 4; ++rg)
#pragma unroll
            for (int c2 = 0; c2 < 2; ++c2) { yn[c2][rg] = hf[(((T0 >> 2) * 4 + rg) * 2 + c2) * 64 + lane]; gn[c2][rg] = go[(size_t)(T0 + rg) * ZW + 16 * c2]; } }
#pragma unroll 1
    for (int step = 0; step < NST; ++step) {
        const int t4 = T0 + DT * step;
        unsigned short yc[2][4], gc[2][4];
        if (MODE && DIR) {
#pragma unroll
            for (int rg = 0; rg < 4; ++rg)
#pragma unroll
                for (int c2 = 0; c2 < 2; ++c2) { yc[c2][rg] = yn[c2][rg]; gc[c2][rg] = gn[c2][rg]; }
            if (step + 1 < NST) {
#pragma unroll
                for (int rg = 0; rg < 4; ++rg)
#pragma unroll
                    for (int c2 = 0; c2 < 2; ++c2) { yn[c2][rg] = hf[((((t4 + DT) >> 2) * 4 + rg) * 2 + c2) * 64 + lane]; gn[c2][rg] = go[(size_t)(t4 + DT + rg) * ZW + 16 * c2]; } } }
        const pg8::bf16x8 a0 = *(const LAS pg8::bf16x8*)(xa + t4 * 128), a1 = *(const LAS pg8::bf16x8*)(xa + t4 * 128 + 64);
        const pg8::bf16x8 ah = half ? a1 : a0;
        f32x4 pa[2], px[2], xd[2];
#pragma unroll
        for (int c2 = 0; c2 < 2; ++c2) { const f32x4 z4 = (f32x4){0.f, 0.f, 0.f, 0.f};
            pa[c2] = __builtin_amdgcn_mfma_f32_16x16x32_bf16(a0, wa[c2][0], z4, 0, 0, 0); pa[c2] = __builtin_amdgcn_mfma_f32_16x16x32_bf16(a1, wa[c2][1], pa[c2], 0, 0, 0);
            px[c2] = __builtin_amdgcn_mfma_f32_16x16x32_bf16(a0, wx[c2][0], z4, 0, 0, 0); px[c2] = __builtin_amdgcn_mfma_f32_16x16x32_bf16(a1, wx[c2][1], px[c2], 0, 0, 0);
            xd[c2] = __builtin_amdgcn_mfma_f32_16x16x32_bf16(ah, idn[c2], z4, 0, 0, 0); }
#pragma unroll
        for (int rr = 0; rr < 4; ++rr) { const int rg = DIR ? 3 - rr : rr;
#pragma unroll
            for (int c2 = 0; c2 < 2; ++c2) {
                const float r_ = sigmoidf_(pa[c2][rg] + ba[c2]), i_ = sigmoidf_(px[c2][rg] + bx[c2]); const float loga = ls8[c2] * r_, av = __expf(loga), mult = fsqrt_(fmaxf(1.f - av * av, 0.f));
                h[c2] = av * h[c2] + mult * i_ * xd[c2][rg]; P[c2] *= av;
                if (MODE) {
                    if (DIR == 0) hf[(((t4 >> 2) * 4 + rg) * 2 + c2) * 64 + lane] = (bf16)f2bf(h[c2]);
                    else yo[(size_t)(t4 + rg) * DM + 16 * c2] = (bf16)f2bf((bf2f(yc[c2][rg]) + h[c2]) * gelu_tanh(bf2f(gc[c2][rg]))); } }
        }
    }
    if (!MODE) {
#pragma unroll
        for (int c2 = 0; c2 < 2; ++c2) { float* ag = agg + (((size_t)ch * 2 + DIR) * 512 + cch + 16 * c2) * 2; ag[0] = P[c2]; ag[1] = h[c2]; } }
}
__device__ __forceinline__ void lru_prepass(const Args& a, int l, int lane, int tok0, int nb, LAS unsigned char* xt) {
    const bf16* Z = (const bf16*)(a.ws + WS_Z);
    int s0, T; seq_of(tok0, s0, T); const int s1 = s0 + T;
    const int oc = lane & 7, tg = lane >> 3, cbase = 64 * nb + 8 * oc; float cw[4][8], cbv[8];
    v4u x[19];
    const int tb = tok0 + 16 * tg - 2;
#pragma unroll
    for (int i = 0; i < 19; ++i) { const int tt = tb + i; x[i] = (v4u){0u, 0u, 0u, 0u}; if (tt >= s0 && tt < s1) x[i] = *(const v4u*)(Z + (size_t)tt * ZW + ZXR + cbase); }
#pragma unroll
    for (int tp = 0; tp < 4; ++tp) { const f32x4* wp = (const f32x4*)(a.in[I_CW] + ((size_t)l * 4 + tp) * 512 + cbase); const f32x4 w0 = wp[0], w1 = wp[1];
        cw[tp][0] = w0.x; cw[tp][1] = w0.y; cw[tp][2] = w0.z; cw[tp][3] = w0.w; cw[tp][4] = w1.x; cw[tp][5] = w1.y; cw[tp][6] = w1.z; cw[tp][7] = w1.w; }
    { const f32x4* bp = (const f32x4*)(a.in[I_CB] + (size_t)l * 512 + cbase); const f32x4 b0 = bp[0], b1 = bp[1]; cbv[0] = b0.x; cbv[1] = b0.y; cbv[2] = b0.z; cbv[3] = b0.w; cbv[4] = b1.x; cbv[5] = b1.y; cbv[6] = b1.z; cbv[7] = b1.w; }
    LDS_WAIT();
#pragma unroll
    for (int i = 0; i < 16; ++i) { float acc[8];
#pragma unroll
        for (int e = 0; e < 8; ++e) acc[e] = cbv[e];
#pragma unroll
        for (int tp = 0; tp < 4; ++tp) { const v4u xx = x[i + tp];
            acc[0] += cw[tp][0] * bflo(xx.x); acc[1] += cw[tp][1] * bfhi(xx.x); acc[2] += cw[tp][2] * bflo(xx.y); acc[3] += cw[tp][3] * bfhi(xx.y);
            acc[4] += cw[tp][4] * bflo(xx.z); acc[5] += cw[tp][5] * bfhi(xx.z); acc[6] += cw[tp][6] * bflo(xx.w); acc[7] += cw[tp][7] * bfhi(xx.w); }
        v4u o; o.x = pk2(acc[0], acc[1]); o.y = pk2(acc[2], acc[3]); o.z = pk2(acc[4], acc[5]); o.w = pk2(acc[6], acc[7]);
        *(LAS v4u*)(xt + (16 * tg + i) * 128 + oc * 16) = o; asm volatile("s_nop 1" ::: "memory"); }
    LDS_WAIT();
}
template <int MODE> __device__ __forceinline__ void ph_scan(const Args& a, const Frame& F, int l) {
    int tid = threadIdx.x; asm volatile("" : "+v"(tid)); int lane = tid & 63; (void)lane;
    LAS unsigned char* slab = F.lds + RING_OFF + F.wave * 16384;
    LAS int* ctr = (LAS int*)(F.lds + MISC_OFF + 64);
    __syncthreads(); if (tid == 0) *ctr = 0; __syncthreads();
    constexpr int NLU = (NLCH / 4) * 16, NSU = (NSCH / 4) * 32;
    const int l0 = (int)((long)NLU * F.vcu / F.G), l1 = (int)((long)NLU * (F.vcu + 1) / F.G), s0u = (int)((long)NSU * F.vcu / F.G), s1u = (int)((long)NSU * (F.vcu + 1) / F.G);
    const int nl = l1 - l0, ntot = nl + (s1u - s0u);
    for (;;) {
        int it = 0; if (lane == 0) it = __hip_atomic_fetch_add(ctr, 1, __ATOMIC_RELAXED, __HIP_MEMORY_SCOPE_WORKGROUP);
        it = __builtin_amdgcn_readfirstlane(it);
        if (it >= ntot) break;
        if (it < nl) { const int u = l0 + it, half = u & 1, nb = (u >> 1) & 7, cq = u >> 4, tok0 = cq * 4 * LCH;
            bf16* hf = (bf16*)(a.ws + WS_HF) + (size_t)u * 4096;
            lru_prepass(a, l, lane, tok0, nb, slab);
            lru_dir<MODE, 0>(a, l, lane, tok0, nb, half, slab, hf); lru_dir<MODE, 1>(a, l, lane, tok0, nb, half, slab, hf);
        } else { const int u = s0u + it - nl, gr = u & 31, cq = u >> 5, tok0 = cq * 4 * SCH;
            bf16* yf = (bf16*)(a.ws + WS_HF + 40 * MiB) + (size_t)u * 4096;
            s5_dir<MODE, 0>(a, l, lane, tok0, gr, slab, yf); s5_dir<MODE, 1>(a, l, lane, tok0, gr, slab, yf); }
    }
    LDS_WAIT();
}

__device__ __forceinline__ void ph_carries(const Args& a, const Frame& F, int l) {
    int tid = threadIdx.x; asm volatile("" : "+v"(tid)); int lane = tid & 63; (void)lane;
    constexpr int NL_LONG = 2 * 2 * 512 * (16384 / LCH / 16), NL_SHORT = 4 * 2 * 512 * (2048 / LCH / 16);
    constexpr int NS_LONG = 2 * 2 * 2048 * (16384 / SCH / 16), NS_SHORT = 4 * 2 * 2048 * (2048 / SCH / 16);
    constexpr int NITEM = NL_LONG + NL_SHORT + NS_LONG + NS_SHORT;
    static_assert(NL_LONG % 512 == 0 && NL_SHORT % 512 == 0 && NS_LONG % 512 == 0 && NS_SHORT % 512 == 0, "item classes are whole workgroups");
    for (int base = F.vcu * NTHR; base < NITEM; base += F.G * NTHR) {
        int it = base + tid;
        if (it < NL_LONG + NL_SHORT) {
            const bool lg = it < NL_LONG; if (!lg) it -= NL_LONG;
            const int W = lg ? (16384 / LCH / 16) : (2048 / LCH / 16); const int seg = it & (W - 1), chain = it / W;
            const int c = chain & 511, dir = (chain >> 9) & 1, sq = chain >> 10; const int s0 = lg ? 8192 + sq * 16384 : sq * 2048, T = lg ? 16384 : 2048; const int c0 = s0 / LCH, nc = T / LCH;
            const f32x2* agg = (const f32x2*)(a.ws + WS_LAGG); float* cin = (float*)(a.ws + WS_LCIN);
            f32x2 v[16]; float A = 1.f, B = 0.f;
#pragma unroll
            for (int j = 0; j < 16; ++j) { const int pos = seg * 16 + j, ch = c0 + (dir ? nc - 1 - pos : pos); v[j] = agg[((size_t)ch * 2 + dir) * 512 + c]; }
#pragma unroll
            for (int j = 0; j < 16; ++j) { B = v[j].x * B + v[j].y; A *= v[j].x; }
            for (int off = 1; off < W; off <<= 1) { const float Ap = __shfl_up(A, off, 64), Bp = __shfl_up(B, off, 64); if (seg >= off) { B = A * Bp + B; A = A * Ap; } }
            float carry = __shfl_up(B, 1, 64); if (seg == 0) carry = 0.f;
#pragma unroll
            for (int j = 0; j < 16; ++j) { const int pos = seg * 16 + j, ch = c0 + (dir ? nc - 1 - pos : pos); cin[((size_t)ch * 2 + dir) * 512 + c] = carry; carry = v[j].x * carry + v[j].y; }
        } else {
            it -= NL_LONG + NL_SHORT;
            const bool lg = it < NS_LONG; if (!lg) it -= NS_LONG;
            const int W = lg ? (16384 / SCH / 16) : (2048 / SCH / 16); const int seg = it & (W - 1), chain = it / W;
            const int p = chain & 63, g = (chain >> 6) & 31, dir = (chain >> 11) & 1, sq = chain >> 12; const int s0 = lg ? 8192 + sq * 16384 : sq * 2048, T = lg ? 16384 : 2048; const int c0 = s0 / SCH, nc = T / SCH;
            const float* TLB = (const float*)(a.ws + WS_TLB); const f32x2* E = (const f32x2*)(a.ws + WS_SEND); f32x2* CIN = (f32x2*)(a.ws + WS_SCIN);
            float pr = TLB[((size_t)(dir * 32 + g) * 64 + p) * 2], pi = TLB[((size_t)(dir * 32 + g) * 64 + p) * 2 + 1];
            static_assert(SCH == 64, "lb^SCH by 6 squarings");
#pragma unroll
            for (int i = 0; i < 6; ++i) { const float nr = pr * pr - pi * pi, ni = 2.f * pr * pi; pr = nr; pi = ni; }
            f32x2 v[16]; float Br = 0.f, Bi = 0.f;
#pragma unroll
            for (int j = 0; j < 16; ++j) { const int pos = seg * 16 + j, ch = c0 + (dir ? nc - 1 - pos : pos); v[j] = E[(((size_t)ch * 2 + dir) * 32 + g) * 64 + p]; }
#pragma unroll
            for (int j = 0; j < 16; ++j) { const float nr = pr * Br - pi * Bi + v[j].x, ni = pr * Bi + pi * Br + v[j].y; Br = nr; Bi = ni; }
            float Ar = pr, Ai = pi;
#pragma unroll
            for (int i = 0; i < 4; ++i) { const float nr = Ar * Ar - Ai * Ai, ni = 2.f * Ar * Ai; Ar = nr; Ai = ni; }
            for (int off = 1; off < W; off <<= 1) { const float Apr = __shfl_up(Ar, off, 64), Api = __shfl_up(Ai, off, 64), Bpr = __shfl_up(Br, off, 64), Bpi = __shfl_up(Bi, off, 64);
                if (seg >= off) { const float nbr = Ar * Bpr - Ai * Bpi + Br, nbi = Ar * Bpi + Ai * Bpr + Bi, nar = Ar * Apr - Ai * Api, nai = Ar * Api + Ai * Apr; Br = nbr; Bi = nbi; Ar = nar; Ai = nai; } }
            float cr = __shfl_up(Br, 1, 64), ci = __shfl_up(Bi, 1, 64); if (seg == 0) { cr = 0.f; ci = 0.f; }
#pragma unroll
            for (int j = 0; j < 16; ++j) { const int pos = seg * 16 + j, ch = c0 + (dir ? nc - 1 - pos : pos); CIN[(((size_t)ch * 2 + dir) * 32 + g) * 64 + p] = (f32x2){cr, ci};
                const float nr = pr * cr - pi * ci + v[j].x, ni = pr * ci + pi * cr + v[j].y; cr = nr; ci = ni; }
        }
    }
}

__device__ __forceinline__ void ph_groupnorm(const Args& a, const Frame& F, int l, bf16* dst = nullptr) {
    int tid = threadIdx.x; asm volatile("" : "+v"(tid)); int lane = tid & 63; (void)lane;
    bf16* Y = (bf16*)(a.ws + WS_Y); const float* g = a.in[I_GOUT] + (size_t)l * DM;
    const int gw = F.vcu * NWAVES + F.wave, NGW = F.G * NWAVES;
    static_assert(NTOK % (256 * NWAVES * 4) == 0 || true, "");
    for (int m0 = gw; m0 < NTOK; m0 += 4 * NGW) {
        v4u w[4][4];
#pragma unroll
        for (int r = 0; r < 4; ++r) { const int m = m0 + r * NGW; const v4u* yr = (const v4u*)(Y + (size_t)(m < NTOK ? m : m0) * DM) + lane;
#pragma unroll
            for (int j = 0; j < 4; ++j) w[r][j] = yr[64 * j]; }
        f32x4 g0[4], g1[4];
#pragma unroll
        for (int j = 0; j < 4; ++j) { const f32x4* gp = (const f32x4*)(g + 8 * (lane + 64 * j)); g0[j] = gp[0]; g1[j] = gp[1]; }
#pragma unroll
        for (int r = 0; r < 4; ++r) { const int m = m0 + r * NGW; float ss[4];
#pragma unroll
            for (int j = 0; j < 4; ++j) { float sq = 0.f;
#pragma unroll
                for (int q = 0; q < 4; ++q) { const float lo = bflo(w[r][j][q]), hi = bfhi(w[r][j][q]); sq += lo * lo + hi * hi; }
                ss[j] = sq; }
            const float sa = wave_sum(ss[0] + ss[1]), sb = wave_sum(ss[2]), sc = wave_sum(ss[3]);
            const float ra = 1.f / sqrtf(sa * (1.f / 1024.f) + EPS), rb = 1.f / sqrtf(sb * (1.f / 512.f) + EPS), rc = 1.f / sqrtf(sc * (1.f / 512.f) + EPS);
            if (m < NTOK) {
                v4u* yo = (dst ? (v4u*)(dst + (size_t)m * DM) : (v4u*)(Y + (size_t)m * DM)) + lane;
#pragma unroll
                for (int j = 0; j < 4; ++j) { const float rr = j < 2 ? ra : (j == 2 ? rb : rc);
                    v4u o; o.x = pk2(bflo(w[r][j].x) * rr * g0[j].x, bfhi(w[r][j].x) * rr * g0[j].y); o.y = pk2(bflo(w[r][j].y) * rr * g0[j].z, bfhi(w[r][j].y) * rr * g0[j].w);
                    o.z = pk2(bflo(w[r][j].z) * rr * g1[j].x, bfhi(w[r][j].z) * rr * g1[j].y); o.w = pk2(bflo(w[r][j].w) * rr * g1[j].z, bfhi(w[r][j].w) * rr * g1[j].w);
                    yo[64 * j] = o; } } }
    }
}

__device__ __forceinline__ void ph_norm2(const Args& a, const Frame& F, int l) {
    int tid = threadIdx.x; asm volatile("" : "+v"(tid)); int lane = tid & 63; (void)lane;
    const int gw = F.vcu * NWAVES + F.wave, NGW = F.G * NWAVES; const float* g = a.in[I_NLG] + (size_t)l * DM; bf16* H = (bf16*)(a.ws + WS_H);
    for (int m = gw; m < NTOK; m += NGW) norm_row_bf16(a.out + (size_t)m * DM, g, H + (size_t)m * DM, lane);
}
__device__ __forceinline__ void ph_final(const Args& a, const Frame& F, float* dst = nullptr) {
    int tid = threadIdx.x; asm volatile("" : "+v"(tid)); int lane = tid & 63; (void)lane;
    const int gw = F.vcu * NWAVES + F.wave, NGW = F.G * NWAVES; const f32x4* gr = (const f32x4*)a.in[I_FING] + lane;
    for (int m0 = gw; m0 < NTOK; m0 += 2 * NGW) {
        f32x4 v[2][8];
#pragma unroll
        for (int r = 0; r < 2; ++r) { const int m = m0 + r * NGW; const f32x4* xr = (const f32x4*)(a.out + (size_t)(m < NTOK ? m : m0) * DM) + lane;
#pragma unroll
            for (int j = 0; j < 8; ++j) v[r][j] = xr[64 * j]; }
#pragma unroll
        for (int r = 0; r < 2; ++r) { const int m = m0 + r * NGW; float sq = 0.f;
#pragma unroll
            for (int j = 0; j < 8; ++j) sq += (v[r][j].x * v[r][j].x + v[r][j].y * v[r][j].y) + (v[r][j].z * v[r][j].z + v[r][j].w * v[r][j].w);
            const float rstd = 1.f / sqrtf(wave_sum(sq) * (1.f / DM) + EPS);
            if (m < NTOK) { f32x4* xo = (dst ? (f32x4*)(dst + (size_t)m * DM) : (f32x4*)(a.out + (size_t)m * DM)) + lane;
#pragma unroll
                for (int j = 0; j < 8; ++j) xo[64 * j] = v[r][j] * rstd * gr[64 * j]; } }
    }
}

__global__ void __launch_bounds__(NTHR, 2) mk_fwd(Args args) {
    extern __shared__ __attribute__((aligned(16))) unsigned char lds[];
    Frame F; F.lds = (LAS unsigned char*)lds; F.ldsg = lds;
    F.tid = threadIdx.x; F.lane = F.tid & 63; F.wave = __builtin_amdgcn_readfirstlane(F.tid >> 6);
    F.G = gridDim.x; { const int bx = blockIdx.x; F.vcu = (F.G % 8 == 0) ? (bx % 8) * (F.G / 8) + bx / 8 : bx; }
    volatile LAS unsigned* MISC = (volatile LAS unsigned*)(F.lds + MISC_OFF);
    for (int u = F.tid; u < (LDS_BYTES - LDSCTL_OFF) / 4; u += NTHR) ((LAS unsigned*)(F.lds + LDSCTL_OFF))[u] = 0u;
    __syncthreads();
    unsigned char* ws = args.ws;
    XcdBarrier bar; bar.bar = (unsigned*)(ws + WS_CTL) + CW_BAR; bar.x = 0; bar.st = nullptr;
#if MK_ONE_LAUNCH
    bar = xcd_barrier_post((unsigned*)(ws + WS_CTL) + CW_BAR, MISC + 8);
#endif
    const int lo = args.ph_lo, hi = args.ph_hi;
#define IN(k) (lo <= (k) && (k) < hi)
#if MK_ONE_LAUNCH
#if PROBE_BAR2
#define SEAM(k) do { if (IN(k) && IN((k) + 1)) { xcd_barrier(bar); xcd_barrier(bar); } } while (0)
#else
#define SEAM(k) do { if (IN(k) && IN((k) + 1)) xcd_barrier(bar); } while (0)
#endif
#else
#define SEAM(k) do { } while (0)
#endif
    for (int l = 0; l < DEPTH; ++l) {
        const int pb = l * PH_PER_LAYER;
        if (IN(pb + 0)) { ph_prologue(args, F, l);
#if PROBE_PRO2
            __syncthreads(); ph_prologue(args, F, l);
#endif
        } SEAM(pb + 0);
        if (IN(pb + 1)) {
            pg8::Gemm g{(const bf16*)(ws + WS_H), (const bf16*)(ws + WS_WIN), NTOK, ZW, DM}; pg8::StaticOrder S; S.init(NTOK, ZW, F.G, (int)blockIdx.x);
            pg8::EpiBf16<0> E{(bf16*)(ws + WS_Z), ZW, (const unsigned long long*)(ws + WS_SSQ) + (size_t)(l * 2) * NTOK, (LAS float*)(F.lds + XTRA_OFF)};
            pg8::gemm_phase<pg8::EpiBf16<0>, pg8::StaticOrder, true, true>(F.lds + RING_OFF, g, S, E);
#if PROBE_WIN2
            pg8::gemm_phase<pg8::EpiBf16<0>, pg8::StaticOrder, true, true>(F.lds + RING_OFF, g, S, E);
#endif
        } SEAM(pb + 1);
        if (IN(pb + 2)) { ph_na_mfma(args, F, l); ph_scan<0>(args, F, l);
#if PROBE_NA2
            __syncthreads(); ph_na_mfma(args, F, l);
#endif
#if PROBE_SCAN2
            ph_scan<0>(args, F, l);
#endif
        } SEAM(pb + 2);
        if (IN(pb + 3)) { ph_carries(args, F, l);
#if PROBE_SCAN2 || PROBE_CAR2
            ph_carries(args, F, l);
#endif
        } SEAM(pb + 3);
        if (IN(pb + 4)) { ph_scan<1>(args, F, l);
#if PROBE_SCAN2
            ph_scan<1>(args, F, l);
#endif
        } SEAM(pb + 4);
        if (IN(pb + 5)) {
            __syncthreads();
            pg8::Gemm g{(const bf16*)(ws + WS_YG), (const bf16*)(ws + WS_WGLU), NTOK, 512, 512}; pg8::StaticOrder S; S.init(NTOK, 512, F.G, (int)blockIdx.x);
            pg8::EpiGlu E{(const bf16*)(ws + WS_YG), (bf16*)(ws + WS_Y), args.in[I_BGLU] + (size_t)l * 512, DM, 1536};
            pg8::gemm_phase<pg8::EpiGlu, pg8::StaticOrder, true, true>(F.lds + RING_OFF, g, S, E);
#if PROBE_GLU2
            pg8::gemm_phase<pg8::EpiGlu, pg8::StaticOrder, true, true>(F.lds + RING_OFF, g, S, E);
#endif
        } SEAM(pb + 5);
        if (IN(pb + 6)) {
#if PROBE_GN2
            ph_groupnorm(args, F, l, (bf16*)(ws + WS_Z));
#endif
            ph_groupnorm(args, F, l); } SEAM(pb + 6);
        if (IN(pb + 7)) {
            pg8::Gemm g{(const bf16*)(ws + WS_Y), (const bf16*)(ws + WS_WOUT), NTOK, DM, DM}; pg8::StaticOrder S; S.init(NTOK, DM, F.G, (int)blockIdx.x);
#if PROBE_WOUT2
            { pg8::EpiResid E2{l == 0 ? args.in[I_XP] : nullptr, l == 0 ? args.in[I_XS] : nullptr, 8192, (float*)(ws + WS_Z), DM, (bf16*)(ws + WS_H), nullptr};
              pg8::gemm_phase<pg8::EpiResid, pg8::StaticOrder, true, true>(F.lds + RING_OFF, g, S, E2); }
#endif
            pg8::EpiResid E{l == 0 ? args.in[I_XP] : nullptr, l == 0 ? args.in[I_XS] : nullptr, 8192, nullptr, DM, (bf16*)(ws + WS_H), (unsigned long long*)(ws + WS_SSQ) + (size_t)(l * 2 + 1) * NTOK};
            pg8::gemm_phase<pg8::EpiResid, pg8::StaticOrder, true, true>(F.lds + RING_OFF, g, S, E);
        } SEAM(pb + 7);
        for (int s = 0; s <= NMLPC; ++s) {
            if (IN(pb + 8 + s)) {
                if (s > 0) {
                    const int c = s - 1;
                    pg8::Gemm g{(const bf16*)(ws + WS_Z + (size_t)(c & 1) * 128 * MiB), (const bf16*)(ws + WS_WDN), MLPC, DM, DFF}; pg8::StaticOrder S; S.init(MLPC, DM, F.G, (int)blockIdx.x);
                    pg8::EpiResid E{nullptr, nullptr, 1 << 30, l + 1 < DEPTH ? nullptr : args.out + (size_t)c * MLPC * DM, DM,
                                    (bf16*)(ws + WS_H) + (size_t)c * MLPC * DM, (unsigned long long*)(ws + WS_SSQ) + (size_t)((l + 1 < DEPTH ? l + 1 : 0) * 2) * NTOK + (size_t)c * MLPC};
#if PROBE_DN2
                    { pg8::EpiResid E2{nullptr, nullptr, 1 << 30, (float*)(ws + WS_Z + 256 * MiB), DM, (bf16*)(ws + WS_H) + (size_t)c * MLPC * DM, nullptr};
                      pg8::gemm_phase<pg8::EpiResid, pg8::StaticOrder, true, true>(F.lds + RING_OFF, g, S, E2); }
#endif
                    pg8::gemm_phase<pg8::EpiResid, pg8::StaticOrder, true, true>(F.lds + RING_OFF, g, S, E);
                }
                if (s < NMLPC) {
                    const int c = s;
                    pg8::Gemm g{(const bf16*)(ws + WS_H) + (size_t)c * MLPC * DM, (const bf16*)(ws + WS_WUP), MLPC, DFF, DM}; pg8::StaticOrder S; S.init(MLPC, DFF, F.G, (int)blockIdx.x);
                    pg8::EpiBf16<1> E{(bf16*)(ws + WS_Z + (size_t)(c & 1) * 128 * MiB), DFF, (const unsigned long long*)(ws + WS_SSQ) + (size_t)(l * 2 + 1) * NTOK + (size_t)c * MLPC, (LAS float*)(F.lds + XTRA_OFF)};
                    pg8::gemm_phase<pg8::EpiBf16<1>, pg8::StaticOrder, true, true>(F.lds + RING_OFF, g, S, E);
#if PROBE_UP2
                    pg8::gemm_phase<pg8::EpiBf16<1>, pg8::StaticOrder, true, true>(F.lds + RING_OFF, g, S, E);
#endif
                }
            } SEAM(pb + 8 + s);
        }
    }
    if (IN(NPHASE - 1)) {
#if PROBE_FIN2
        ph_final(args, F, (float*)(ws + WS_Z));
#endif
        ph_final(args, F); }
#undef IN
#undef SEAM
}

extern "C" void kernel_launch(void* const* d_in, const int* in_sizes, int n_in, void* d_out, int out_size, void* d_ws, size_t ws_size, hipStream_t stream) {
    static int grid = 0;
    if (grid == 0) {
        if (n_in != 28 || out_size != NTOK * DM || ws_size < WS_END) { fprintf(stderr, "kernel_launch: unexpected shapes (n_in %d out %d ws %zu)\n", n_in, out_size, ws_size); grid = -1; return; }
        int dev = 0, cus = 0, per_cu = 0;
        if (hipGetDevice(&dev) != hipSuccess || hipDeviceGetAttribute(&cus, hipDeviceAttributeMultiprocessorCount, dev) != hipSuccess) { grid = -1; return; }
        if (hipFuncSetAttribute((const void*)mk_fwd, hipFuncAttributeMaxDynamicSharedMemorySize, LDS_BYTES) != hipSuccess) { fprintf(stderr, "kernel_launch: hipFuncSetAttribute failed\n"); grid = -1; return; }
        if (hipOccupancyMaxActiveBlocksPerMultiprocessor(&per_cu, (const void*)mk_fwd, NTHR, LDS_BYTES) != hipSuccess || per_cu < 1) fprintf(stderr, "kernel_launch: occupancy query says %d\n", per_cu);
        (void)hipGetLastError();
        grid = cus;
    }
    if (grid < 0) return;
    if (hipMemsetAsync((char*)d_ws + WS_CTL, 0, CTL_ZERO_BYTES, stream) != hipSuccess) return;
    if (hipMemsetAsync((char*)d_ws + WS_SSQ, 0, SSQ_BYTES, stream) != hipSuccess) return;
    Args a{};
    for (int i = 0; i < 28; ++i) a.in[i] = (const float*)d_in[i];
    a.out = (float*)d_out; a.ws = (unsigned char*)d_ws;
#if MK_ONE_LAUNCH
    a.ph_lo = 0; a.ph_hi = NPHASE;
    hipLaunchKernelGGL(mk_fwd, dim3(grid), dim3(NTHR), LDS_BYTES, stream, a);
#else
    for (int ph = 0; ph < NPHASE; ++ph) { a.ph_lo = ph; a.ph_hi = ph + 1; hipLaunchKernelGGL(mk_fwd, dim3(grid), dim3(NTHR), LDS_BYTES, stream, a); }
#endif
}
```

Before: 15.16 ms.

## Store input-projection output head-major for attention and tweak softmax bias and sum

The input-projection GEMM epilogue now writes Q/K/V head-major ([head][token][64]) and packs the LRU and S5 columns into a narrower 1536-wide row region. The neighbourhood-attention, LRU and S5 readers are updated to match, which gives contiguous per-head loads in place of rows strided by 4608. The attention inner loop also precomputes the relative-position bias and mask for interior rows and feeds them as the MFMA accumulator init. It uses exp2 with a folded scale and computes the row sum with a ones-vector MFMA rather than shuffles. This adds epilogue address complexity and a bf16-rounded softmax sum, which may slightly change numerics.

```diff
diff --git a/kernel.hip b/kernel.hip
--- a/kernel.hip
+++ b/kernel.hip
@@ -52,6 +52,10 @@
         for (int ai = 0; ai < 2; ++ai)
 #pragma unroll
             for (int m = 0; m < 4; ++m) { bf16_t* rowp = O + (size_t)(row0 + ai * HALF + m * 16) * ldc + col0; const float r = rs[ai][m];
+                if (ACT == 2) {
+                    const size_t row = (size_t)(row0 + ai * HALF + m * 16);
+                    rowp = (u.pn < 12) ? O + ((size_t)((u.pn >> 2) * 16 + (u.pn & 3) * 4 + wc) * ldc + row) * 64 + 8 * fq
+                                       : O + (size_t)48 * ldc * 64 + row * 1536 + (u.pn - 12) * 256 + wc * 64 + 8 * fq; }
 #pragma unroll
                 for (int bj = 0; bj < 2; ++bj) { f32x4 v0 = acc[ai][bj][m][0] * r, v1 = acc[ai][bj][m][1] * r;
                     if (ACT == 1) {
@@ -311,6 +315,8 @@
 constexpr size_t WS_TLB = 93 * MiB;
 constexpr size_t WS_TBB = 93 * MiB + 65536;
 constexpr size_t WS_H = 96 * MiB;
+constexpr size_t WS_ZR = 256 * MiB + (size_t)48 * NTOK * 64 * 2;
+constexpr int ZRW = 1536, RXR = 0, RGT = 512, RXS = 1024;
 constexpr size_t WS_Z = 256 * MiB;
 constexpr size_t WS_Y = 616 * MiB;
 constexpr size_t WS_YG = 776 * MiB;
@@ -548,6 +554,7 @@
                     v2u* o8 = (v2u*)(XB + (size_t)m * DM) + lane;
 #pragma unroll
                     for (int j = 0; j < 8; ++j) { v2u o; o.x = pk2(v[r][j].x, v[r][j].y); o.y = pk2(v[r][j].z, v[r][j].w); o8[64 * j] = o; } } } } }
+
 }
 
 __device__ __forceinline__ void ph_na_simple(const Args& a, const Frame& F, int l) {
@@ -607,11 +614,11 @@
 #define NA_SWZ(col_) (((((col_) >> 3) & 3) << 1) | (((col_) >> 1) & 1))
 #define NA_ROW_DMA(zoff_, row_, slotbase_) do { \
         _Pragma("unroll") for (int _j = 0; _j < 2; ++_j) { const int _col = c0 + 8 * _j + (lane >> 3); \
-            const bf16* _gp = Z + (size_t)(s0 + (row_) * 64 + _col) * ZW + (zoff_) + h * 64 + (((lane & 7) ^ NA_SWZ(_col)) * 8); \
+            const bf16* _gp = Z + ((size_t)((zoff_) / 64 + h) * NTOK + (s0 + (row_) * 64 + _col)) * 64 + (((lane & 7) ^ NA_SWZ(_col)) * 8); \
             glds16_asm(_gp, (unsigned)(size_t)(L + (slotbase_) + (c0 + 8 * _j) * 128)); } } while (0)
 #define NA_BAR() asm volatile("s_barrier" ::: "memory")
     pg8::bf16x8 qn0, qn1;
-    { int s0, R, h, r; NA_ITEM(i0, s0, R, h, r); const bf16* qp = Z + (size_t)(s0 + r * 64 + c) * ZW + h * 64 + 8 * g; qn0 = *(const pg8::bf16x8*)qp; qn1 = *(const pg8::bf16x8*)(qp + 32); }
+    { int s0, R, h, r; NA_ITEM(i0, s0, R, h, r); const bf16* qp = Z + ((size_t)h * NTOK + (s0 + r * 64 + c)) * 64 + 8 * g; qn0 = *(const pg8::bf16x8*)qp; qn1 = *(const pg8::bf16x8*)(qp + 32); }
     v2u st0, st1, st2, st3; bf16* stp = Y;
     st0 = st1 = st2 = st3 = (v2u){0u, 0u};
     int it = i0;
@@ -623,12 +630,21 @@
 #pragma unroll
             for (int i = 0; i < 16; ++i) { const int id = w * 16 + i, t = id >> 6, ri = (id >> 3) & 7, j8 = id & 7, row = rs + ri;
                 const int colw = 8 * j8 + (lane >> 3);
-                const bf16* gp = Z + (size_t)(s0 + row * 64 + colw) * ZW + (t ? ZV : ZK) + h * 64 + (((lane & 7) ^ NA_SWZ(colw)) * 8);
+                const bf16* gp = Z + ((size_t)((t ? 32 : 16) + h) * NTOK + (s0 + row * 64 + colw)) * 64 + (((lane & 7) ^ NA_SWZ(colw)) * 8);
                 glds16_asm(gp, (unsigned)(size_t)(L + (t ? VR : KR) + (row % 9) * 8192 + j8 * 1024)); }
             if (tid < 465) ((LAS float*)(L + BIAS))[tid] = a.in[I_RPB][((size_t)l * 16 + h) * 465 + tid];
             VM_WAIT(); LDS_WAIT();
             __syncthreads();
         }
+        float ti[4][2][4];
+        { const LAS float* bt = (const LAS float*)(L + BIAS);
+#pragma unroll
+          for (int kk = 0; kk < 4; ++kk)
+#pragma unroll
+              for (int blk = 0; blk < 2; ++blk)
+#pragma unroll
+                  for (int rg = 0; rg < 4; ++rg) { const int col = kc0 + 8 * g + 4 * blk + rg; const int dc = min(max(col - c + 15, 0), 30); const bool valid = (unsigned)(col - cs) < 16u;
+                      ti[kk][blk][rg] = valid ? 8.f * bt[(kk + 4 * half + 3) * 31 + dc] : -INFINITY; } }
         if (half == 1) NA_BAR();
         for (int j = 0; j < m; ++j) {
             const int r = r0 + j, rs = min(max(r - 4, 0), R - 8);
@@ -638,7 +654,7 @@
             if (it + j + 1 < i1) {
                 int s0n, Rn, hn, rn; NA_ITEM(it + j + 1, s0n, Rn, hn, rn);
                 if (half == 0 && j + 1 < m) { const int rsn = min(max(rn - 4, 0), Rn - 8); if (rsn > rs) { NA_ROW_DMA(ZK, rsn + 7, KR + ((rsn + 7) % 9) * 8192); NA_ROW_DMA(ZV, rsn + 7, VR + ((rsn + 7) % 9) * 8192); } }
-                const bf16* qp = Z + (size_t)(s0n + rn * 64 + c) * ZW + hn * 64 + 8 * g; qn0 = *(const pg8::bf16x8*)qp; qn1 = *(const pg8::bf16x8*)(qp + 32);
+                const bf16* qp = Z + ((size_t)hn * NTOK + (s0n + rn * 64 + c)) * 64 + 8 * g; qn0 = *(const pg8::bf16x8*)qp; qn1 = *(const pg8::bf16x8*)(qp + 32);
             }
             const int tokrow0 = s0 + r * 64;
             f32x4 sc[4][2];
@@ -648,32 +664,35 @@
 #pragma unroll
                 for (int blk = 0; blk < 2; ++blk) { const int col = kc0 + 8 * (q >> 2) + 4 * blk + (q & 3); const int sw = NA_SWZ(col);
                     kf[kk][blk][0] = *(const LAS pg8::bf16x8*)(kb + col * 128 + ((g ^ sw) * 16)); kf[kk][blk][1] = *(const LAS pg8::bf16x8*)(kb + col * 128 + (((4 + g) ^ sw) * 16)); } }
-            const LAS float* bh = (const LAS float*)(L + BIAS) + (rs + 4 * half - r + 7) * 31;
-            float bv[4][2][4];
-#pragma unroll
-            for (int blk = 0; blk < 2; ++blk)
-#pragma unroll
-                for (int rg = 0; rg < 4; ++rg) { const int dc = min(max(kc0 + 8 * g + 4 * blk + rg - c + 15, 0), 30);
-#pragma unroll
-                    for (int kk = 0; kk < 4; ++kk) bv[kk][blk][rg] = bh[kk * 31 + dc]; }
+            const bool interior = (rs == r - 4);
             __builtin_amdgcn_sched_barrier(0);
 #pragma unroll
             for (int kk = 0; kk < 4; ++kk)
 #pragma unroll
-                for (int blk = 0; blk < 2; ++blk) sc[kk][blk] = __builtin_amdgcn_mfma_f32_16x16x32_bf16(kf[kk][blk][0], qf0, (f32x4){0.f, 0.f, 0.f, 0.f}, 0, 0, 0);
+                for (int blk = 0; blk < 2; ++blk) { f32x4 ini = (f32x4){0.f, 0.f, 0.f, 0.f};
+                    if (interior) ini = (f32x4){ti[kk][blk][0], ti[kk][blk][1], ti[kk][blk][2], ti[kk][blk][3]};
+                    sc[kk][blk] = __builtin_amdgcn_mfma_f32_16x16x32_bf16(kf[kk][blk][0], qf0, ini, 0, 0, 0); }
 #pragma unroll
             for (int kk = 0; kk < 4; ++kk)
 #pragma unroll
                 for (int blk = 0; blk < 2; ++blk) sc[kk][blk] = __builtin_amdgcn_mfma_f32_16x16x32_bf16(kf[kk][blk][1], qf1, sc[kk][blk], 0, 0, 0);
             __builtin_amdgcn_sched_barrier(0);
+            if (!interior) {
+                const LAS float* bh = (const LAS float*)(L + BIAS) + (rs + 4 * half - r + 7) * 31;
+#pragma unroll
+                for (int blk = 0; blk < 2; ++blk)
+#pragma unroll
+                    for (int rg = 0; rg < 4; ++rg) { const int col = kc0 + 8 * g + 4 * blk + rg; const int dc = min(max(col - c + 15, 0), 30); const bool valid = (unsigned)(col - cs) < 16u;
+#pragma unroll
+                        for (int kk = 0; kk < 4; ++kk) sc[kk][blk][rg] = valid ? sc[kk][blk][rg] + 8.f * bh[kk * 31 + dc] : -INFINITY; }
+            }
             float mx = -INFINITY;
 #pragma unroll
             for (int kk = 0; kk < 4; ++kk)
 #pragma unroll
                 for (int blk = 0; blk < 2; ++blk)
 #pragma unroll
-                    for (int rg = 0; rg < 4; ++rg) { const int col = kc0 + 8 * g + 4 * blk + rg; const bool valid = (unsigned)(col - cs) < 16u;
-                        const float s = valid ? sc[kk][blk][rg] * 0.125f + bv[kk][blk][rg] : -INFINITY; sc[kk][blk][rg] = s; mx = fmaxf(mx, s); }
+                    for (int rg = 0; rg < 4; ++rg) mx = fmaxf(mx, sc[kk][blk][rg]);
             mx = fmaxf(mx, __shfl_xor(mx, 16)); mx = fmaxf(mx, __shfl_xor(mx, 32));
             LDS_WAIT();
             __syncthreads();
@@ -687,15 +706,21 @@
                     const s16x4_t lo = __builtin_amdgcn_ds_read_tr16_b64_v4i16((LAS s16x4_t*)(vb0 + ((ch ^ sw0) * 16))), hi = __builtin_amdgcn_ds_read_tr16_b64_v4i16((LAS s16x4_t*)(vb1 + ((ch ^ sw1) * 16)));
                     vfr[kk][db] = __builtin_shufflevector(lo, hi, 0, 1, 2, 3, 4, 5, 6, 7); } }
             __builtin_amdgcn_sched_barrier(0);
-            float sum = 0.f; pg8::bf16x8 pf[4];
+            pg8::bf16x8 pf[4];
+            constexpr float CS = 0.125f * 1.4426950408889634f;
+            const float nm = -mx * CS;
 #pragma unroll
             for (int kk = 0; kk < 4; ++kk) { float p[8];
 #pragma unroll
                 for (int blk = 0; blk < 2; ++blk)
 #pragma unroll
-                    for (int rg = 0; rg < 4; ++rg) { const float e = __expf(sc[kk][blk][rg] - mx); p[4 * blk + rg] = e; sum += e; }
+                    for (int rg = 0; rg < 4; ++rg) p[4 * blk + rg] = __builtin_amdgcn_exp2f(__builtin_fmaf(sc[kk][blk][rg], CS, nm));
                 v4u wv; wv.x = pk2(p[0], p[1]); wv.y = pk2(p[2], p[3]); wv.z = pk2(p[4], p[5]); wv.w = pk2(p[6], p[7]); pf[kk] = __builtin_bit_cast(pg8::bf16x8, wv); }
-            sum += __shfl_xor(sum, 16); sum += __shfl_xor(sum, 32);
+            f32x4 osum = (f32x4){0.f, 0.f, 0.f, 0.f};
+            { const v4u onesw = (v4u){0x3f803f80u, 0x3f803f80u, 0x3f803f80u, 0x3f803f80u}; const pg8::bf16x8 ones = __builtin_bit_cast(pg8::bf16x8, onesw);
+#pragma unroll
+              for (int kk = 0; kk < 4; ++kk) osum = __builtin_amdgcn_mfma_f32_16x16x32_bf16(ones, pf[kk], osum, 0, 0, 0); }
+            const float sum = osum[0];
             f32x4 o[4];
 #pragma unroll
             for (int db = 0; db < 4; ++db) o[db] = (f32x4){0.f, 0.f, 0.f, 0.f};
@@ -711,7 +736,7 @@
                 VM_WAIT();
             } else {
                 const v4u w0 = *(const LAS v4u*)mg, w1 = *(const LAS v4u*)(mg + 16); const f32x2 ml = *(const LAS f32x2*)(mg + 32);
-                const float mm = fmaxf(mx, ml.x), a0 = __expf(mx - mm), a1 = __expf(ml.x - mm); const float inv = frcp(sum * a0 + ml.y * a1);
+                const float mm = fmaxf(mx, ml.x), a0 = __builtin_amdgcn_exp2f((mx - mm) * CS), a1 = __builtin_amdgcn_exp2f((ml.x - mm) * CS); const float inv = frcp(sum * a0 + ml.y * a1);
                 const float sa = a0 * inv, sb = a1 * inv;
                 stp = Y + (size_t)(tokrow0 + c) * DM + h * 64 + 4 * g;
                 st0.x = pk2(o[0][0] * sa + bflo(w0.x) * sb, o[0][1] * sa + bfhi(w0.x) * sb); st0.y = pk2(o[0][2] * sa + bflo(w0.y) * sb, o[0][3] * sa + bfhi(w0.y) * sb);
@@ -842,7 +867,7 @@
 }
 
 template <int MODE, int DIR> __device__ __forceinline__ void s5_dir(const Args& a, int l, int lane, int tok0, int gr, LAS unsigned char* st, bf16* yf) {
-    const bf16* Z = (const bf16*)(a.ws + WS_Z); bf16* YG = (bf16*)(a.ws + WS_YG);
+    const bf16* Z = (const bf16*)(a.ws + WS_ZR); bf16* YG = (bf16*)(a.ws + WS_YG);
     float* E = (float*)(a.ws + WS_SEND); const float* CIN = (const float*)(a.ws + WS_SCIN); const float* TLB = (const float*)(a.ws + WS_TLB);
     const int n = lane & 15, g = lane >> 4, dg = DIR * 32 + gr, ch = tok0 / SCH + g;
     pg8::bf16x8 bbf[8], cf[4];
@@ -857,16 +882,16 @@
     for (int cb = 0; cb < 4; ++cb) { const size_t ix = ((size_t)dg * 64 + 16 * cb + n) * 2; lbr[cb] = TLB[ix]; lbi[cb] = TLB[ix + 1];
         if (MODE) { const size_t cx = ((((size_t)ch * 2 + DIR) * 32 + gr) * 64 + 16 * cb + n) * 2; sr[cb] = CIN[cx]; si[cb] = CIN[cx + 1]; } else { sr[cb] = 0.f; si[cb] = 0.f; } }
     const float dsk = MODE ? a.in[I_SD][(size_t)l * 512 + 16 * gr + n] : 0.f;
-    const bf16* ua = Z + (size_t)(tok0 + (n >> 2) * SCH + (n & 3)) * ZW + ZXS + 16 * gr + 8 * (g & 1);
+    const bf16* ua = Z + (size_t)(tok0 + (n >> 2) * SCH + (n & 3)) * ZRW + RXS + 16 * gr + 8 * (g & 1);
     bf16* yo = YG + (size_t)(tok0 + g * SCH) * 512 + 16 * gr + n;
-    const bf16* xo = Z + (size_t)(tok0 + g * SCH) * ZW + ZXS + 16 * gr + n;
+    const bf16* xo = Z + (size_t)(tok0 + g * SCH) * ZRW + RXS + 16 * gr + n;
     constexpr int NST = SCH / 4, T0 = DIR ? (SCH - 4) : 0, DT = DIR ? -4 : 4;
-    pg8::bf16x8 un = *(const pg8::bf16x8*)(ua + (size_t)T0 * ZW);
+    pg8::bf16x8 un = *(const pg8::bf16x8*)(ua + (size_t)T0 * ZRW);
     unsigned short ygn[4], xsn[4];
     if (MODE && DIR) {
         VM_WAIT();
 #pragma unroll
-        for (int rg = 0; rg < 4; ++rg) { ygn[rg] = yf[((T0 >> 2) * 4 + rg) * 64 + lane]; xsn[rg] = xo[(size_t)(T0 + rg) * ZW]; } }
+        for (int rg = 0; rg < 4; ++rg) { ygn[rg] = yf[((T0 >> 2) * 4 + rg) * 64 + lane]; xsn[rg] = xo[(size_t)(T0 + rg) * ZRW]; } }
 #pragma unroll 1
     for (int step = 0; step < NST; ++step) {
         const int t4 = T0 + DT * step;
@@ -874,10 +899,10 @@
         if (MODE && DIR) {
 #pragma unroll
             for (int rg = 0; rg < 4; ++rg) { ygc[rg] = ygn[rg]; xsc[rg] = xsn[rg]; } }
-        if (step + 1 < NST) { un = *(const pg8::bf16x8*)(ua + (size_t)(t4 + DT) * ZW);
+        if (step + 1 < NST) { un = *(const pg8::bf16x8*)(ua + (size_t)(t4 + DT) * ZRW);
             if (MODE && DIR) {
 #pragma unroll
-                for (int rg = 0; rg < 4; ++rg) { ygn[rg] = yf[(((t4 + DT) >> 2) * 4 + rg) * 64 + lane]; xsn[rg] = xo[(size_t)(t4 + DT + rg) * ZW]; } } }
+                for (int rg = 0; rg < 4; ++rg) { ygn[rg] = yf[(((t4 + DT) >> 2) * 4 + rg) * 64 + lane]; xsn[rg] = xo[(size_t)(t4 + DT + rg) * ZRW]; } } }
         f32x4 in[8];
 #pragma unroll
         for (int c = 0; c < 8; ++c) in[c] = __builtin_amdgcn_mfma_f32_16x16x32_bf16(u8, bbf[c], (f32x4){0.f, 0.f, 0.f, 0.f}, 0, 0, 0);
@@ -908,7 +933,7 @@
 }
 
 template <int MODE, int DIR> __device__ __forceinline__ void lru_dir(const Args& a, int l, int lane, int tok0, int nb, int half, const LAS unsigned char* xt, bf16* hf) {
-    const bf16* Z = (const bf16*)(a.ws + WS_Z); bf16* Y = (bf16*)(a.ws + WS_Y);
+    const bf16* Z = (const bf16*)(a.ws + WS_ZR); bf16* Y = (bf16*)(a.ws + WS_Y);
     float* agg = (float*)(a.ws + WS_LAGG); const float* cin = (const float*)(a.ws + WS_LCIN);
     const int n = lane & 15, g = lane >> 4, ch = tok0 / LCH + g;
     pg8::bf16x8 wa[2][2], wx[2][2];
@@ -931,7 +956,7 @@
         h[c2] = MODE ? cin[((size_t)ch * 2 + DIR) * 512 + c] : 0.f; P[c2] = 1.f; }
     const LAS unsigned char* xa = xt + ((n >> 2) * LCH + (n & 3)) * 128 + g * 16;
     bf16* yo = Y + (size_t)(tok0 + g * LCH) * DM + 1024 + cch;
-    const bf16* go = Z + (size_t)(tok0 + g * LCH) * ZW + ZGT + cch;
+    const bf16* go = Z + (size_t)(tok0 + g * LCH) * ZRW + RGT + cch;
     constexpr int NST = LCH / 4, T0 = DIR ? (LCH - 4) : 0, DT = DIR ? -4 : 4;
     unsigned short yn[2][4], gn[2][4];
     if (MODE && DIR) {
@@ -939,7 +964,7 @@
 #pragma unroll
         for (int rg = 0; rg < 4; ++rg)
 #pragma unroll
-            for (int c2 = 0; c2 < 2; ++c2) { yn[c2][rg] = hf[(((T0 >> 2) * 4 + rg) * 2 + c2) * 64 + lane]; gn[c2][rg] = go[(size_t)(T0 + rg) * ZW + 16 * c2]; } }
+            for (int c2 = 0; c2 < 2; ++c2) { yn[c2][rg] = hf[(((T0 >> 2) * 4 + rg) * 2 + c2) * 64 + lane]; gn[c2][rg] = go[(size_t)(T0 + rg) * ZRW + 16 * c2]; } }
 #pragma unroll 1
     for (int step = 0; step < NST; ++step) {
         const int t4 = T0 + DT * step;
@@ -953,7 +978,7 @@
 #pragma unroll
                 for (int rg = 0; rg < 4; ++rg)
 #pragma unroll
-                    for (int c2 = 0; c2 < 2; ++c2) { yn[c2][rg] = hf[((((t4 + DT) >> 2) * 4 + rg) * 2 + c2) * 64 + lane]; gn[c2][rg] = go[(size_t)(t4 + DT + rg) * ZW + 16 * c2]; } } }
+                    for (int c2 = 0; c2 < 2; ++c2) { yn[c2][rg] = hf[((((t4 + DT) >> 2) * 4 + rg) * 2 + c2) * 64 + lane]; gn[c2][rg] = go[(size_t)(t4 + DT + rg) * ZRW + 16 * c2]; } } }
         const pg8::bf16x8 a0 = *(const LAS pg8::bf16x8*)(xa + t4 * 128), a1 = *(const LAS pg8::bf16x8*)(xa + t4 * 128 + 64);
         const pg8::bf16x8 ah = half ? a1 : a0;
         f32x4 pa[2], px[2], xd[2];
@@ -978,13 +1003,13 @@
         for (int c2 = 0; c2 < 2; ++c2) { float* ag = agg + (((size_t)ch * 2 + DIR) * 512 + cch + 16 * c2) * 2; ag[0] = P[c2]; ag[1] = h[c2]; } }
 }
 __device__ __forceinline__ void lru_prepass(const Args& a, int l, int lane, int tok0, int nb, LAS unsigned char* xt) {
-    const bf16* Z = (const bf16*)(a.ws + WS_Z);
+    const bf16* Z = (const bf16*)(a.ws + WS_ZR);
     int s0, T; seq_of(tok0, s0, T); const int s1 = s0 + T;
     const int oc = lane & 7, tg = lane >> 3, cbase = 64 * nb + 8 * oc; float cw[4][8], cbv[8];
     v4u x[19];
     const int tb = tok0 + 16 * tg - 2;
 #pragma unroll
-    for (int i = 0; i < 19; ++i) { const int tt = tb + i; x[i] = (v4u){0u, 0u, 0u, 0u}; if (tt >= s0 && tt < s1) x[i] = *(const v4u*)(Z + (size_t)tt * ZW + ZXR + cbase); }
+    for (int i = 0; i < 19; ++i) { const int tt = tb + i; x[i] = (v4u){0u, 0u, 0u, 0u}; if (tt >= s0 && tt < s1) x[i] = *(const v4u*)(Z + (size_t)tt * ZRW + RXR + cbase); }
 #pragma unroll
     for (int tp = 0; tp < 4; ++tp) { const f32x4* wp = (const f32x4*)(a.in[I_CW] + ((size_t)l * 4 + tp) * 512 + cbase); const f32x4 w0 = wp[0], w1 = wp[1];
         cw[tp][0] = w0.x; cw[tp][1] = w0.y; cw[tp][2] = w0.z; cw[tp][3] = w0.w; cw[tp][4] = w1.x; cw[tp][5] = w1.y; cw[tp][6] = w1.z; cw[tp][7] = w1.w; }
@@ -1166,10 +1191,10 @@
         } SEAM(pb + 0);
         if (IN(pb + 1)) {
             pg8::Gemm g{(const bf16*)(ws + WS_H), (const bf16*)(ws + WS_WIN), NTOK, ZW, DM}; pg8::StaticOrder S; S.init(NTOK, ZW, F.G, (int)blockIdx.x);
-            pg8::EpiBf16<0> E{(bf16*)(ws + WS_Z), ZW, (const unsigned long long*)(ws + WS_SSQ) + (size_t)(l * 2) * NTOK, (LAS float*)(F.lds + XTRA_OFF)};
-            pg8::gemm_phase<pg8::EpiBf16<0>, pg8::StaticOrder, true, true>(F.lds + RING_OFF, g, S, E);
+            pg8::EpiBf16<2> E{(bf16*)(ws + WS_Z), NTOK, (const unsigned long long*)(ws + WS_SSQ) + (size_t)(l * 2) * NTOK, (LAS float*)(F.lds + XTRA_OFF)};
+            pg8::gemm_phase<pg8::EpiBf16<2>, pg8::StaticOrder, true, true>(F.lds + RING_OFF, g, S, E);
 #if PROBE_WIN2
-            pg8::gemm_phase<pg8::EpiBf16<0>, pg8::StaticOrder, true, true>(F.lds + RING_OFF, g, S, E);
+            pg8::gemm_phase<pg8::EpiBf16<2>, pg8::StaticOrder, true, true>(F.lds + RING_OFF, g, S, E);
 #endif
         } SEAM(pb + 1);
         if (IN(pb + 2)) { ph_na_mfma(args, F, l); ph_scan<0>(args, F, l);
```

Measured after the change: 15.14 ms (median of 2 runs). Within noise of the previous version (-0.1%).
